# Performance work log

Hardware: AMD Instinct MI355X
Metric: run time of the kernel (lower is better)

## Reference

```python
"""Hybrid decoder trunk: DEPTH layers of
  x += W_o( sig(g_A) * U_A(FoX attention) + sig(g_B) * U_B(short gated conv) )   [parallel gated merge]
  x += memory cross-attention (4 heads) into mem                                  [pre-RMSNorm, QK-norm]
  x += SwiGLU FFN                                                                  [pre-RMSNorm]
Inputs: x (BATCH, SEQ, D_MODEL) f32, mem (BATCH, MEM_TOKENS, D_MODEL) f32, per-layer parameters stacked on a leading DEPTH axis.
Output: (BATCH, SEQ, D_MODEL).
"""
import jax, jax.numpy as jnp
from jax import lax

D_MODEL = 1024
BATCH = 8
SEQ = 2048
DEPTH = 4

FOX_HEAD_DIM = 64
FOX_WIDTH = D_MODEL // 2
N_FOX_HEADS = FOX_WIDTH // FOX_HEAD_DIM
CONV_WIDTH = D_MODEL // 2
CONV_KERNEL = 3
N_MEM_HEADS = 4
MEM_HEAD_DIM = 128
MEM_WIDTH = N_MEM_HEADS * MEM_HEAD_DIM
MEM_TOKENS = 256
D_FF = -(-(8 * D_MODEL) // (3 * 256)) * 256
Q_BLOCK = 128
EPS = 1e-6
IN_SPLITS = (FOX_WIDTH, FOX_WIDTH, FOX_WIDTH, N_FOX_HEADS, CONV_WIDTH, CONV_WIDTH, CONV_WIDTH, D_MODEL, D_MODEL)
IN_WIDTH = sum(IN_SPLITS)


def rmsnorm(x, g):
    xf = x.astype(jnp.float32)
    y = xf * lax.rsqrt(jnp.mean(xf * xf, axis=-1, keepdims=True) + EPS)
    return (y * g.astype(jnp.float32)).astype(x.dtype)


def split_cols(p, sizes):
    out, start = [], 0
    for s in sizes:
        out.append(p[..., start:start + s])
        start += s
    return out


def forgetting_attention(q, k, v, log_f):
    """q,k,v: (B,T,H,hd); log_f: (B,T,H) f32. Causal softmax attention with
    logit[t,s] += sum_{s<j<=t} log f[j], swept in Q_BLOCK-query blocks over the causal key prefix."""
    b, t, h, hd = q.shape
    q = q.transpose(0, 2, 1, 3)
    k = k.transpose(0, 2, 1, 3)
    v = v.transpose(0, 2, 1, 3)
    c = jnp.cumsum(log_f, axis=1).transpose(0, 2, 1)
    scale = hd ** -0.5
    outs = []
    for i in range(t // Q_BLOCK):
        qs, ke = i * Q_BLOCK, (i + 1) * Q_BLOCK
        s = jnp.einsum('bhqd,bhkd->bhqk', q[:, :, qs:ke], k[:, :, :ke],
                       preferred_element_type=jnp.float32) * scale
        s = s + (c[:, :, qs:ke, None] - c[:, :, None, :ke])
        mask = (qs + jnp.arange(Q_BLOCK))[:, None] >= jnp.arange(ke)[None, :]
        p = jax.nn.softmax(jnp.where(mask, s, -jnp.inf), axis=-1).astype(v.dtype)
        outs.append(jnp.einsum('bhqk,bhkd->bhqd', p, v[:, :, :ke]))
    o = jnp.concatenate(outs, axis=2)
    return o.transpose(0, 2, 1, 3).reshape(b, t, h * hd)


def causal_depthwise_conv(z, w):
    """z: (B,T,C); w: (CONV_KERNEL, C); y[t] = sum_i w[i] * z[t - (K-1) + i]."""
    ch = z.shape[-1]
    return lax.conv_general_dilated(
        z, w.astype(z.dtype)[:, None, :], window_strides=(1,),
        padding=[(CONV_KERNEL - 1, 0)], dimension_numbers=('NWC', 'WIO', 'NWC'),
        feature_group_count=ch)


def hybrid_mixer(u, w_in, b_f, q_gain, k_gain, conv_w, w_up_a, w_up_b, w_o):
    b, t, _ = u.shape
    p = u @ w_in
    q, k, v, f_logit, z, gate_b_in, gate_c_in, g_a, g_b = split_cols(p, IN_SPLITS)
    q = rmsnorm(q.reshape(b, t, N_FOX_HEADS, FOX_HEAD_DIM), q_gain)
    k = rmsnorm(k.reshape(b, t, N_FOX_HEADS, FOX_HEAD_DIM), k_gain)
    v = v.reshape(b, t, N_FOX_HEADS, FOX_HEAD_DIM)
    log_f = jax.nn.log_sigmoid(f_logit.astype(jnp.float32) + b_f.astype(jnp.float32))
    a_out = forgetting_attention(q, k, v, log_f)
    c_out = gate_b_in * causal_depthwise_conv(gate_c_in * z, conv_w)
    merged = jax.nn.sigmoid(g_a) * (a_out @ w_up_a) + jax.nn.sigmoid(g_b) * (c_out @ w_up_b)
    return merged @ w_o


def memory_attention(u, mem_n, w_cq, w_ckv, cq_gain, ck_gain, w_co):
    b, t, _ = u.shape
    m = mem_n.shape[1]
    q = rmsnorm((u @ w_cq).reshape(b, t, N_MEM_HEADS, MEM_HEAD_DIM), cq_gain)
    kv = mem_n @ w_ckv
    k = rmsnorm(kv[..., :MEM_WIDTH].reshape(b, m, N_MEM_HEADS, MEM_HEAD_DIM), ck_gain)
    v = kv[..., MEM_WIDTH:].reshape(b, m, N_MEM_HEADS, MEM_HEAD_DIM)
    s = jnp.einsum('bthd,bmhd->bhtm', q, k, preferred_element_type=jnp.float32) * (MEM_HEAD_DIM ** -0.5)
    p = jax.nn.softmax(s, axis=-1).astype(v.dtype)
    o = jnp.einsum('bhtm,bmhd->bthd', p, v).reshape(b, t, MEM_WIDTH)
    return o @ w_co


def swiglu(u, w_gu, w_down):
    gu = u @ w_gu
    return (jax.nn.silu(gu[..., :D_FF]) * gu[..., D_FF:]) @ w_down


def setup_inputs(seed: int = 0) -> dict:
    key = jax.random.key(seed)
    ks = jax.random.split(key, 24)
    L, D = DEPTH, D_MODEL

    def w(k, shape, fan_in):
        return jax.random.normal(k, shape, jnp.float32) * (fan_in ** -0.5)

    def gain(k, shape):
        return 1.0 + 0.05 * jax.random.normal(k, shape, jnp.float32)

    return {
        "x": jax.random.normal(ks[0], (BATCH, SEQ, D), jnp.float32),
        "mem": jax.random.normal(ks[1], (BATCH, MEM_TOKENS, D), jnp.float32),
        "norm_mix": gain(ks[2], (L, D)),
        "w_in": w(ks[3], (L, D, IN_WIDTH), D),
        "b_f": 2.0 + 0.5 * jax.random.normal(ks[4], (L, N_FOX_HEADS), jnp.float32),
        "q_gain": gain(ks[5], (L, FOX_HEAD_DIM)),
        "k_gain": gain(ks[6], (L, FOX_HEAD_DIM)),
        "conv_w": w(ks[7], (L, CONV_KERNEL, CONV_WIDTH), CONV_KERNEL),
        "w_up_a": w(ks[8], (L, FOX_WIDTH, D), FOX_WIDTH),
        "w_up_b": w(ks[9], (L, CONV_WIDTH, D), CONV_WIDTH),
        "w_o": w(ks[10], (L, D, D), 2 * D),
        "norm_mem_q": gain(ks[11], (L, D)),
        "norm_mem_kv": gain(ks[12], (L, D)),
        "w_cq": w(ks[13], (L, D, MEM_WIDTH), D),
        "w_ckv": w(ks[14], (L, D, 2 * MEM_WIDTH), D),
        "cq_gain": gain(ks[15], (L, MEM_HEAD_DIM)),
        "ck_gain": gain(ks[16], (L, MEM_HEAD_DIM)),
        "w_co": w(ks[17], (L, MEM_WIDTH, D), MEM_WIDTH),
        "norm_ffn": gain(ks[18], (L, D)),
        "w_gu": w(ks[19], (L, D, 2 * D_FF), D),
        "w_down": w(ks[20], (L, D_FF, D), D_FF),
    }


def reference(x, mem, norm_mix, w_in, b_f, q_gain, k_gain, conv_w, w_up_a, w_up_b, w_o,
              norm_mem_q, norm_mem_kv, w_cq, w_ckv, cq_gain, ck_gain, w_co,
              norm_ffn, w_gu, w_down):
    h = x
    for l in range(DEPTH):
        h = h + hybrid_mixer(rmsnorm(h, norm_mix[l]), w_in[l], b_f[l], q_gain[l], k_gain[l],
                             conv_w[l], w_up_a[l], w_up_b[l], w_o[l])
        h = h + memory_attention(rmsnorm(h, norm_mem_q[l]), rmsnorm(mem, norm_mem_kv[l]),
                                 w_cq[l], w_ckv[l], cq_gain[l], ck_gain[l], w_co[l])
        h = h + swiglu(rmsnorm(h, norm_ffn[l]), w_gu[l], w_down[l])
    return h
```

## Files before the change

kernel.hip:

```cpp
#include <hip/hip_runtime.h>
#include <hip/hip_cooperative_groups.h>
#include <cstdio>
#include <cstdint>
namespace cg = cooperative_groups;
namespace pg8 {
#define PG8_LAS __attribute__((address_space(3)))
typedef unsigned short bf16_t;
typedef short bf16x8 __attribute__((ext_vector_type(8)));
typedef float f32x4 __attribute__((ext_vector_type(4)));
typedef unsigned u32x4 __attribute__((ext_vector_type(4)));
constexpr int BM = 256, BK = 64, HALF = 128, HTB = HALF * BK * 2  , STAGE_BYTES = 8 * HTB, NXCD = 8, WGM = 8;

__host__ __device__ __forceinline__ int lds_byte(int r, int c) { const int st = (r >> 4) * 2 + (c >> 5), rr = r & 15, cc = c & 31, ob = rr * 64 + cc * 2; return st * 1024 + (ob ^ (((ob >> 9) & 1) << 5)); }
__host__ __device__ __forceinline__ void stage_rc(int b, int& R, int& C) { const int st = b / 1024, sb = b % 1024, swz = sb ^ (((sb >> 9) & 1) << 5); R = (st >> 1) * 16 + swz / 64; C = (st & 1) * 32 + (swz % 64) / 2; }
__host__ __device__ __forceinline__ int perm32(int rho) { const int n = rho >> 4, i = rho & 15; return 8 * (i >> 2) + 4 * n + (i & 3); }

struct Unit { int pm, pn; };
struct Gemm { const bf16_t* A; const bf16_t* Bt; int M, N, K; };

struct StaticOrder {
    int nM, nN, nwg, G, c;
    __host__ __device__ void init(int M, int N, int G_, int c_) { nM = M / BM; nN = N / BM; nwg = nM * nN; G = G_; c = c_; }
    __host__ __device__ bool next(int i, Unit& u) const {
        const long L = (long)i * G + c; if (L >= nwg) return false;
        int wgid = (int)L; { const int q = nwg / NXCD, r = nwg % NXCD, xcd = wgid % NXCD, off = wgid / NXCD; wgid = (xcd < r ? xcd * (q + 1) : r * (q + 1) + (xcd - r) * q) + off; }
        const int nig = WGM * nN, gid = wgid / nig, fm = gid * WGM, gsz = (nM - fm) < WGM ? (nM - fm) : WGM;
        u.pm = fm + ((wgid % nig) % gsz); u.pn = (wgid % nig) / gsz; return true;
    }
    __device__ __forceinline__ void a_ready(const Unit&) const {}
    __device__ __forceinline__ void done(const Unit&) const {}
};

__device__ __forceinline__ unsigned cvt_pk_bf16(float lo, float hi) { unsigned r; asm volatile("v_cvt_pk_bf16_f32 %0, %1, %2" : "=v"(r) : "v"(lo), "v"(hi)); return r; }
__device__ __forceinline__ float bf_lo(unsigned w) { return __uint_as_float(w << 16); }
__device__ __forceinline__ float bf_hi(unsigned w) { return __uint_as_float(w & 0xffff0000u); }
__device__ __forceinline__ u32x4 pack8(const f32x4 v0, const f32x4 v1) { u32x4 w; w.x = cvt_pk_bf16(v0[0], v0[1]); w.y = cvt_pk_bf16(v0[2], v0[3]); w.z = cvt_pk_bf16(v1[0], v1[1]); w.w = cvt_pk_bf16(v1[2], v1[3]); return w; }
__device__ __forceinline__ void unpack8(const u32x4 w, f32x4& v0, f32x4& v1) { v0 = (f32x4){bf_lo(w.x), bf_hi(w.x), bf_lo(w.y), bf_hi(w.y)}; v1 = (f32x4){bf_lo(w.z), bf_hi(w.z), bf_lo(w.w), bf_hi(w.w)}; }
__device__ __forceinline__ float sigmoidf_(float x) { return __builtin_amdgcn_rcpf(1.0f + __builtin_amdgcn_exp2f(-1.4426950408889634f * x)); }

constexpr int MTOK = 16384;
constexpr float QSCALE = 0.125f * 1.4426950408889634f;
constexpr float NEPS = 1e-6f;

struct EpiPlain {
    static constexpr bool PERM = true, AFTER_DRAIN = false;
    bf16_t* O; int ldc;
    __device__ __forceinline__ void operator()(const f32x4 (&acc)[2][2][4][2], const Unit& u, int wr, int wc, int fr, int fq) const {
        const int row0 = u.pm * BM + wr * 64 + fr, col0 = u.pn * BM + wc * 32 + 8 * fq;
#pragma unroll
        for (int ai = 0; ai < 2; ++ai)
#pragma unroll
            for (int m = 0; m < 4; ++m) { bf16_t* rowp = O + (size_t)(row0 + ai * HALF + m * 16) * ldc + col0;
#pragma unroll
                for (int bj = 0; bj < 2; ++bj) *(u32x4*)(rowp + bj * HALF) = pack8(acc[ai][bj][m][0], acc[ai][bj][m][1]); }
    }
};

struct EpiIn {
    static constexpr bool PERM = true, AFTER_DRAIN = false;
    bf16_t* P; const float* qg; const float* kg;
    __device__ __forceinline__ void operator()(const f32x4 (&acc)[2][2][4][2], const Unit& u, int wr, int wc, int fr, int fq) const {
        const int pn = u.pn; int mode, ldc, ct; bf16_t* base;
        if (pn < 12) { const int b = pn >> 1; base = P + (size_t)b * ((size_t)MTOK * 512); ldc = 512; ct = (pn & 1) * 256; mode = (b == 0) ? 1 : (b == 1) ? 2 : 0; }
        else { const int b = (pn - 12) >> 2; base = P + (size_t)6 * MTOK * 512 + (size_t)b * ((size_t)MTOK * 1024); ldc = 1024; ct = ((pn - 12) & 3) * 256; mode = 3; }
        const int row0 = u.pm * BM + wr * 64 + fr, dcol = ct + 64 * wc + 8 * fq;
        f32x4 gv[2][2];
        if (mode == 1 || mode == 2) { const float* g = (mode == 1) ? qg : kg; const float sc = (mode == 1) ? QSCALE : 1.0f;
#pragma unroll
            for (int bj = 0; bj < 2; ++bj)
#pragma unroll
                for (int n = 0; n < 2; ++n) gv[bj][n] = *(const f32x4*)(g + 32 * bj + 8 * fq + 4 * n) * sc; }
#pragma unroll
        for (int ai = 0; ai < 2; ++ai)
#pragma unroll
            for (int m = 0; m < 4; ++m) {
                f32x4 v[2][2];
#pragma unroll
                for (int bj = 0; bj < 2; ++bj)
#pragma unroll
                    for (int n = 0; n < 2; ++n) v[bj][n] = acc[ai][bj][m][n];
                if (mode == 1 || mode == 2) {
                    float ss = 0.f;
#pragma unroll
                    for (int bj = 0; bj < 2; ++bj)
#pragma unroll
                        for (int n = 0; n < 2; ++n) { const f32x4 x = v[bj][n]; ss += (x[0] * x[0] + x[1] * x[1]) + (x[2] * x[2] + x[3] * x[3]); }
                    ss += __shfl_xor(ss, 16); ss += __shfl_xor(ss, 32);
                    const float rs = __builtin_amdgcn_rsqf(ss * (1.0f / 64.0f) + NEPS);
#pragma unroll
                    for (int bj = 0; bj < 2; ++bj)
#pragma unroll
                        for (int n = 0; n < 2; ++n) v[bj][n] = v[bj][n] * rs * gv[bj][n];
                } else if (mode == 3) {
#pragma unroll
                    for (int bj = 0; bj < 2; ++bj)
#pragma unroll
                        for (int n = 0; n < 2; ++n) { f32x4 x = v[bj][n]; x[0] = sigmoidf_(x[0]); x[1] = sigmoidf_(x[1]); x[2] = sigmoidf_(x[2]); x[3] = sigmoidf_(x[3]); v[bj][n] = x; }
                }
                bf16_t* rowp = base + (size_t)(row0 + ai * HALF + m * 16) * ldc + dcol;
#pragma unroll
                for (int bj = 0; bj < 2; ++bj) *(u32x4*)(rowp + 32 * bj) = pack8(v[bj][0], v[bj][1]);
            }
    }
};

template <bool ADD> struct EpiGate {
    static constexpr bool PERM = true, AFTER_DRAIN = false;
    const bf16_t* G; bf16_t* Mg;
    __device__ __forceinline__ void operator()(const f32x4 (&acc)[2][2][4][2], const Unit& u, int wr, int wc, int fr, int fq) const {
        const int row0 = u.pm * BM + wr * 64 + fr, col0 = u.pn * BM + wc * 32 + 8 * fq;
#pragma unroll
        for (int ai = 0; ai < 2; ++ai)
#pragma unroll
            for (int m = 0; m < 4; ++m) { const size_t off = (size_t)(row0 + ai * HALF + m * 16) * 1024 + col0;
#pragma unroll
                for (int bj = 0; bj < 2; ++bj) { f32x4 g0, g1; unpack8(*(const u32x4*)(G + off + bj * HALF), g0, g1);
                    f32x4 r0 = g0 * acc[ai][bj][m][0], r1 = g1 * acc[ai][bj][m][1];
                    if (ADD) { f32x4 p0, p1; unpack8(*(const u32x4*)(Mg + off + bj * HALF), p0, p1); r0 += p0; r1 += p1; }
                    *(u32x4*)(Mg + off + bj * HALF) = pack8(r0, r1); } }
    }
};

struct EpiResid {
    static constexpr bool PERM = false, AFTER_DRAIN = false;
    const float* base; float* out;
    __device__ __forceinline__ void operator()(const f32x4 (&acc)[2][2][4][2], const Unit& u, int wr, int wc, int fr, int fq) const {
        const int row0 = u.pm * BM + wr * 64 + fr, col0 = u.pn * BM + wc * 32 + 4 * fq;
#pragma unroll
        for (int ai = 0; ai < 2; ++ai)
#pragma unroll
            for (int m = 0; m < 4; ++m) { const size_t off = (size_t)(row0 + ai * HALF + m * 16) * 1024 + col0;
#pragma unroll
                for (int bj = 0; bj < 2; ++bj)
#pragma unroll
                    for (int n = 0; n < 2; ++n) { const f32x4 b = *(const f32x4*)(base + off + bj * HALF + n * 16); *(f32x4*)(out + off + bj * HALF + n * 16) = b + acc[ai][bj][m][n]; }
                if (m & 1) asm volatile("" ::: "memory"); }
    }
};

struct EpiSwiglu {
    static constexpr bool PERM = true, AFTER_DRAIN = false;
    bf16_t* O;
    __device__ __forceinline__ void operator()(const f32x4 (&acc)[2][2][4][2], const Unit& u, int wr, int wc, int fr, int fq) const {
        const int row0 = u.pm * BM + wr * 64 + fr, col0 = u.pn * HALF + wc * 32 + 8 * fq;
#pragma unroll
        for (int ai = 0; ai < 2; ++ai)
#pragma unroll
            for (int m = 0; m < 4; ++m) { f32x4 r[2];
#pragma unroll
                for (int n = 0; n < 2; ++n) { const f32x4 g = acc[ai][0][m][n], v = acc[ai][1][m][n];
#pragma unroll
                    for (int e = 0; e < 4; ++e) r[n][e] = g[e] * sigmoidf_(g[e]) * v[e]; }
                *(u32x4*)(O + (size_t)(row0 + ai * HALF + m * 16) * 2816 + col0) = pack8(r[0], r[1]); }
    }
};

template <class Epi, class Sched, bool ALIGN_EPI = false, bool SP2 = false>
__device__ __forceinline__ void gemm_phase(PG8_LAS unsigned char* lds, const Gemm g, const Sched& S, const Epi& E) {
    int tid_ = threadIdx.x; asm volatile("" : "+v"(tid_));
    const int tid = tid_, wid = __builtin_amdgcn_readfirstlane(tid >> 6), lane = tid & 63, wr = wid >> 2, wc = wid & 3, fr = lane & 15, fq = lane >> 4;
    const int K = g.K, nt = K / BK;
    unsigned voffA[2], voffB[2];
#pragma unroll
    for (int i = 0; i < 2; ++i) { int R, C; stage_rc(tid * 16 + i * 8192, R, C); const int Rb = Epi::PERM ? ((R & ~31) + perm32(R & 31)) : R;
        voffA[i] = (unsigned)(R * K + C) * 2u; voffB[i] = (unsigned)(Rb * K + C) * 2u; }
    const size_t kstep = (size_t)(BK * 2);
    const size_t hstep = (size_t)HALF * K * 2;
    const size_t tstep = 2 * hstep;
    const unsigned ldsw = (unsigned)wid * 1024u;
    const int aoff = lds_byte(wr * 64 + fr, fq * 8), boff = lds_byte(wc * 32 + fr, fq * 8);
#define PG8_SA(b, h) (((b) * 2 + (h)) * HTB)
#define PG8_SB(b, h) ((4 + (b) * 2 + (h)) * HTB)
#define PG8_STAGE(bufoff, gbase, voff) do { _Pragma("unroll") for (int _i = 0; _i < 2; ++_i) \
        __builtin_amdgcn_global_load_lds((const unsigned*)((const char*)(gbase) + (voff)[_i]), (PG8_LAS unsigned*)(lds + (bufoff) + ldsw + _i * 8192), 16, 0, 0); } while (0)
#define PG8_LDA(dst, b, h) do { _Pragma("unroll") for (int m = 0; m < 4; ++m) _Pragma("unroll") for (int k = 0; k < 2; ++k) dst[m][k] = *(const PG8_LAS bf16x8*)(lds + PG8_SA(b, h) + aoff + m * 2048 + k * 1024); } while (0)
#define PG8_LDB(dst, b, h) do { _Pragma("unroll") for (int n = 0; n < 2; ++n) _Pragma("unroll") for (int k = 0; k < 2; ++k) dst[n][k] = *(const PG8_LAS bf16x8*)(lds + PG8_SB(b, h) + boff + n * 2048 + k * 1024); } while (0)
#define PG8_MMA(ai, bj, At, Bt) do { __builtin_amdgcn_s_setprio(1); _Pragma("unroll") for (int m = 0; m < 4; ++m) _Pragma("unroll") for (int n = 0; n < 2; ++n) _Pragma("unroll") for (int k = 0; k < 2; ++k) \
        acc[ai][bj][m][n] = __builtin_amdgcn_mfma_f32_16x16x32_bf16(Bt[n][k], At[m][k], acc[ai][bj][m][n], 0, 0, 0); __builtin_amdgcn_s_setprio(0); } while (0)
#define PG8_WAIT_V(n) asm volatile("s_waitcnt vmcnt(" #n ")" ::: "memory")
#define PG8_WAIT_L(n) asm volatile("s_waitcnt lgkmcnt(" #n ")" ::: "memory")
#define PG8_BAR __builtin_amdgcn_s_barrier()
#define PG8_SCHED __builtin_amdgcn_sched_barrier(0)
    Unit cur, nxt; int ui = 0;
    if (!S.next(0, cur)) return;
    f32x4 acc[2][2][4][2];
#pragma unroll
    for (int a = 0; a < 2; ++a)
#pragma unroll
        for (int b = 0; b < 2; ++b)
#pragma unroll
            for (int m = 0; m < 4; ++m)
#pragma unroll
                for (int n = 0; n < 2; ++n) acc[a][b][m][n] = (f32x4){0.f, 0.f, 0.f, 0.f};
    bf16x8 At[4][2], B0[2][2], B1[2][2];
    const char* cA = (const char*)g.A + (size_t)cur.pm * tstep; const char* cB = (const char*)g.Bt + (size_t)cur.pn * tstep;
    S.a_ready(cur);
    if constexpr (SP2) {
        PG8_STAGE(PG8_SB(0, 0), cB, voffB); PG8_STAGE(PG8_SB(0, 1), cB + hstep, voffB); PG8_STAGE(PG8_SA(0, 0), cA, voffA); PG8_STAGE(PG8_SA(0, 1), cA + hstep, voffA);
        if (wr == 1) PG8_BAR;
        PG8_WAIT_V(2); PG8_BAR;
        PG8_STAGE(PG8_SB(1, 0), cB + kstep, voffB); PG8_STAGE(PG8_SA(1, 0), cA + kstep, voffA); PG8_STAGE(PG8_SB(1, 1), cB + hstep + kstep, voffB);
        PG8_WAIT_V(6); PG8_BAR;
    } else {
        PG8_STAGE(PG8_SB(0, 0), cB, voffB); PG8_STAGE(PG8_SA(0, 0), cA, voffA); PG8_STAGE(PG8_SB(0, 1), cB + hstep, voffB); PG8_STAGE(PG8_SA(0, 1), cA + hstep, voffA);
        if (wr == 1) PG8_BAR;
        PG8_WAIT_V(4); PG8_BAR;
        PG8_STAGE(PG8_SB(1, 0), cB + kstep, voffB); PG8_STAGE(PG8_SA(1, 0), cA + kstep, voffA); PG8_STAGE(PG8_SB(1, 1), cB + hstep + kstep, voffB);
        PG8_WAIT_V(6); PG8_BAR;
    }
    for (;;) {
        const bool has_next = S.next(ui + 1, nxt);
        const char* nA = has_next ? (const char*)g.A + (size_t)nxt.pm * tstep : cA; const char* nB = has_next ? (const char*)g.Bt + (size_t)nxt.pn * tstep : cB;
        for (int t = 0; t < nt; t += 2) {
            const bool last = (t == nt - 2);
            const char* a1 = cA + (size_t)(t + 1) * kstep;
            const char* a2 = last ? nA : cA + (size_t)(t + 2) * kstep; const char* b2 = last ? nB : cB + (size_t)(t + 2) * kstep;
            const char* a3 = a2 + kstep; const char* b3 = b2 + kstep;
            if (last && has_next) S.a_ready(nxt);
            if constexpr (SP2) {
            PG8_LDB(B0, 0, 0); PG8_LDB(B1, 0, 1); PG8_SCHED; PG8_LDA(At, 0, 0); PG8_STAGE(PG8_SA(1, 1), a1 + hstep, voffA);
            PG8_WAIT_V(8); PG8_WAIT_L(0); PG8_BAR; PG8_MMA(0, 0, At, B0); PG8_MMA(0, 1, At, B1); PG8_BAR; PG8_SCHED;
            PG8_LDA(At, 0, 1); PG8_STAGE(PG8_SB(0, 0), b2, voffB); PG8_STAGE(PG8_SB(0, 1), b2 + hstep, voffB); PG8_STAGE(PG8_SA(0, 0), a2, voffA);
            PG8_WAIT_V(8); PG8_WAIT_L(0); PG8_BAR; PG8_MMA(1, 0, At, B0); PG8_MMA(1, 1, At, B1); PG8_BAR; PG8_SCHED;
            PG8_LDB(B0, 1, 0); PG8_LDB(B1, 1, 1); PG8_SCHED; PG8_LDA(At, 1, 0); PG8_STAGE(PG8_SA(0, 1), a2 + hstep, voffA);
            PG8_WAIT_V(8); PG8_WAIT_L(0); PG8_BAR; PG8_MMA(0, 0, At, B0); PG8_MMA(0, 1, At, B1); PG8_BAR; PG8_SCHED;
            PG8_LDA(At, 1, 1); PG8_STAGE(PG8_SB(1, 0), b3, voffB); PG8_STAGE(PG8_SB(1, 1), b3 + hstep, voffB); PG8_STAGE(PG8_SA(1, 0), a3, voffA);
            PG8_WAIT_V(8); PG8_WAIT_L(0); PG8_BAR; PG8_MMA(1, 0, At, B0); PG8_MMA(1, 1, At, B1); PG8_BAR; PG8_SCHED;
            } else {
            PG8_LDB(B0, 0, 0); PG8_SCHED; PG8_LDA(At, 0, 0); PG8_STAGE(PG8_SA(1, 1), a1 + hstep, voffA);
            PG8_WAIT_L(8); PG8_BAR; PG8_WAIT_L(0); PG8_MMA(0, 0, At, B0); PG8_BAR; PG8_SCHED;
            PG8_LDB(B1, 0, 1); PG8_STAGE(PG8_SB(0, 0), b2, voffB);
            PG8_BAR; PG8_WAIT_L(0); PG8_MMA(0, 1, At, B1); PG8_BAR;
            PG8_LDA(At, 0, 1); PG8_STAGE(PG8_SA(0, 0), a2, voffA);
            PG8_BAR; PG8_WAIT_L(0); PG8_MMA(1, 0, At, B0); PG8_BAR; PG8_SCHED;
            PG8_STAGE(PG8_SB(0, 1), b2 + hstep, voffB);
            PG8_WAIT_V(6); PG8_BAR; PG8_MMA(1, 1, At, B1); PG8_BAR;
            PG8_LDB(B0, 1, 0); PG8_SCHED; PG8_LDA(At, 1, 0); PG8_STAGE(PG8_SA(0, 1), a2 + hstep, voffA);
            PG8_WAIT_L(8); PG8_BAR; PG8_WAIT_L(0); PG8_MMA(0, 0, At, B0); PG8_BAR; PG8_SCHED;
            PG8_LDB(B1, 1, 1); PG8_STAGE(PG8_SB(1, 0), b3, voffB);
            PG8_BAR; PG8_WAIT_L(0); PG8_MMA(0, 1, At, B1); PG8_BAR;
            PG8_LDA(At, 1, 1); PG8_STAGE(PG8_SA(1, 0), a3, voffA);
            PG8_BAR; PG8_WAIT_L(0); PG8_MMA(1, 0, At, B0); PG8_BAR; PG8_SCHED;
            PG8_STAGE(PG8_SB(1, 1), b3 + hstep, voffB);
            PG8_WAIT_V(6); PG8_BAR; PG8_MMA(1, 1, At, B1); PG8_BAR;
            }
        }
        if constexpr (ALIGN_EPI) { if (wr == 0) PG8_BAR; }
        if constexpr (!Epi::AFTER_DRAIN) { E(acc, cur, wr, wc, fr, fq); S.done(cur); }
        if (!has_next) break;
#pragma unroll
        for (int a = 0; a < 2; ++a)
#pragma unroll
            for (int b = 0; b < 2; ++b)
#pragma unroll
                for (int m = 0; m < 4; ++m)
#pragma unroll
                    for (int n = 0; n < 2; ++n) acc[a][b][m][n] = (f32x4){0.f, 0.f, 0.f, 0.f};
        cur = nxt; cA = nA; cB = nB; ++ui;
        if constexpr (ALIGN_EPI) { if (wr == 1) PG8_BAR; }
    }
    PG8_WAIT_V(0);
    if constexpr (!ALIGN_EPI) { if (wr == 0) PG8_BAR; }
    PG8_BAR;
    if constexpr (Epi::AFTER_DRAIN) { E.fused(acc, cur, wr, wc, fr, fq, lds, wid, lane); S.done(cur); }
#undef PG8_SA
#undef PG8_SB
#undef PG8_STAGE
#undef PG8_LDA
#undef PG8_LDB
#undef PG8_MMA
#undef PG8_WAIT_V
#undef PG8_WAIT_L
#undef PG8_BAR
#undef PG8_SCHED
}
}

#define LAS __attribute__((address_space(3)))
using pg8::bf16_t; using pg8::bf16x8; using pg8::f32x4; using pg8::u32x4;
typedef float f32x16 __attribute__((ext_vector_type(16)));
typedef short v4i16_t __attribute__((ext_vector_type(4)));
typedef unsigned u32x2 __attribute__((ext_vector_type(2)));

constexpr int M = 16384, T = 2048, NBATCH = 8, D = 1024, DEPTH = 4, INW = 5128, NIN = 5120, DFF = 2816, NGU = 5632, MEMT = 256, MROWS = NBATCH * MEMT;
constexpr float LOG2E = 1.4426950408889634f;
constexpr float MSCALE = 0.08838834764831845f * 1.4426950408889634f;
constexpr size_t MiB = 1u << 20;
constexpr size_t WS_LOGF = 1 * MiB;
constexpr size_t WS_CUM = WS_LOGF + 512 * 1024;
constexpr size_t WS_W = 2 * MiB;
constexpr size_t W_IN = 0, W_UA = 5242880, W_UB = 5767168, W_O = 6291456, W_CQ = 7340032, W_CO = 7864320, W_GU = 8388608, W_DN = 14155776, W_LAYER = 17039360;
constexpr size_t WS_U = WS_W + 130 * MiB;
constexpr size_t WS_KVM = WS_U + 32 * MiB;
constexpr size_t WS_P = WS_KVM + 16 * MiB;
constexpr size_t WS_END = WS_P + 160 * MiB;
static_assert(W_LAYER * 2 * 4 == 130 * MiB, "weights");
constexpr size_t P_Q = 0, P_K = 16 * MiB, P_V = 32 * MiB, P_Z = 48 * MiB, P_GB = 64 * MiB, P_GC = 80 * MiB, P_SGA = 96 * MiB, P_SGB = 128 * MiB;
constexpr size_t P_MRG = P_K;
constexpr size_t P_QM = P_Z;
constexpr size_t P_ACT = 0;
constexpr size_t P_MEMHAT = 0;
constexpr size_t P_WCKV = 16 * MiB;
constexpr int LDS_BYTES = 147456;

__device__ __forceinline__ float wave_sum(float v) {
#pragma unroll
    for (int o = 1; o < 64; o <<= 1) v += __shfl_xor(v, o);
    return v;
}
__device__ __forceinline__ unsigned pk2(float lo, float hi) { return pg8::cvt_pk_bf16(lo, hi); }

__device__ __forceinline__ int srcmap(int map, int n) {
    if (map == 1) { const int tile = n >> 8, c = n & 255; const int o = tile * 256 + 64 * ((c >> 5) & 3) + 32 * (c >> 7) + (c & 31); return o >= 1536 ? o + 8 : o; }
    if (map == 2) { const int tile = n >> 8, c = n & 255; return c < 128 ? tile * 128 + c : DFF + tile * 128 + (c - 128); }
    return n;
}
__device__ __forceinline__ void cvt_item(const float* W, int K, int Nsrc, int nblk, bf16_t* dst, int map, const float* gain, LAS float* scr, int item, int lane) {
    const int kb = item / nblk, nb = item % nblk, k0 = 64 * kb, n0 = 64 * nb;
    const int sc = srcmap(map, n0 + lane);
    const float* src = W + (size_t)k0 * Nsrc + sc;
#pragma unroll 8
    for (int i = 0; i < 64; ++i) { float v = src[(size_t)i * Nsrc]; if (gain) v *= gain[k0 + i]; scr[i * 65 + lane] = v; }
    asm volatile("s_waitcnt lgkmcnt(0)" ::: "memory");
    const int c = lane & 7;
#pragma unroll
    for (int j = 0; j < 8; ++j) { const int n = (lane >> 3) + 8 * j; const LAS float* s = scr + (8 * c) * 65 + n;
        u32x4 o; o.x = pk2(s[0], s[65]); o.y = pk2(s[2 * 65], s[3 * 65]); o.z = pk2(s[4 * 65], s[5 * 65]); o.w = pk2(s[6 * 65], s[7 * 65]);
        *(u32x4*)(dst + (size_t)(n0 + n) * K + k0 + 8 * c) = o; }
    asm volatile("s_waitcnt lgkmcnt(0)" ::: "memory");
}
struct CvtJob { const float* W; int K, Nsrc, Ndst, map; bf16_t* dst; const float* gain; };

template <bool FLOGIT>
__device__ __forceinline__ void norm_rows(const float* src, const float* gain, bf16_t* dst, int nrows, int gw, int NGW, int lane, LAS const float* wf, const float* bf, float* logf) {
    f32x4 gv[4];
#pragma unroll
    for (int j = 0; j < 4; ++j) gv[j] = gain ? ((const f32x4*)gain)[lane + 64 * j] : (f32x4){1.f, 1.f, 1.f, 1.f};
    for (int row = gw; row < nrows; row += NGW) {
        const f32x4* xr = (const f32x4*)(src + (size_t)row * D) + lane;
        f32x4 v[4]; float ss = 0.f;
#pragma unroll
        for (int j = 0; j < 4; ++j) { v[j] = xr[64 * j]; ss += (v[j][0] * v[j][0] + v[j][1] * v[j][1]) + (v[j][2] * v[j][2] + v[j][3] * v[j][3]); }
        const float rstd = 1.0f / sqrtf(wave_sum(ss) * (1.0f / D) + 1e-6f);
        u32x2* o8 = (u32x2*)(dst + (size_t)row * D) + lane;
#pragma unroll
        for (int j = 0; j < 4; ++j) { v[j] = v[j] * rstd * gv[j]; u32x2 w; w.x = pk2(v[j][0], v[j][1]); w.y = pk2(v[j][2], v[j][3]); o8[64 * j] = w; }
        if (FLOGIT) {
            float a[8];
#pragma unroll
            for (int i = 0; i < 8; ++i) a[i] = 0.f;
#pragma unroll
            for (int j = 0; j < 4; ++j)
#pragma unroll
                for (int e = 0; e < 4; ++e) { const LAS f32x4* wp = (const LAS f32x4*)(wf + ((j * 4 + e) * 64 + lane) * 8); const f32x4 w0 = wp[0], w1 = wp[1]; const float x = v[j][e];
                    a[0] += x * w0[0]; a[1] += x * w0[1]; a[2] += x * w0[2]; a[3] += x * w0[3]; a[4] += x * w1[0]; a[5] += x * w1[1]; a[6] += x * w1[2]; a[7] += x * w1[3]; }
            float mine = 0.f;
#pragma unroll
            for (int i = 0; i < 8; ++i) { const float s = wave_sum(a[i]); if (lane == i) mine = s; }
            if (lane < 8) { const float x = mine + bf[lane]; logf[(size_t)row * 8 + lane] = fminf(x, 0.f) - log1pf(expf(-fabsf(x))); }
        }
    }
}

__device__ __forceinline__ int crow(int r, int hi) { return (r & 3) + 8 * (r >> 2) + 4 * hi; }
template <int HD, bool FOX>
__device__ __forceinline__ void attn_unit(LAS unsigned char* lds, const bf16_t* Qb, int ldq, const bf16_t* Kb, const bf16_t* Vb, int ldk, bf16_t* Ob, int nkt, int tband, const float* cp, int q0, const float* qgain, const float* kgain) {
    constexpr int KS = HD / 16, DB = HD / 32, NCH = HD / 64, KP = HD * 2 + 16, KBUF = 64 * KP, VBUF = DB * 4096;
    constexpr int OFF_K = 0, OFF_V = 2 * KBUF, OFF_CK = OFF_V + 2 * VBUF, OFF_WS = OFF_CK + 512;
    int tid_ = threadIdx.x; asm volatile("" : "+v"(tid_));
    const int tid = tid_, lane = tid & 63, wid = __builtin_amdgcn_readfirstlane(tid >> 6), r32 = lane & 31, hi = lane >> 5;
    LAS float* wsf = (LAS float*)(lds + OFF_WS) + wid * 64;
    bf16x8 qr[KS];
    { const bf16_t* qrow = Qb + (size_t)(wid * 32 + r32) * ldq + hi * 8;
#pragma unroll
      for (int ks = 0; ks < KS; ++ks) qr[ks] = *(const bf16x8*)(qrow + ks * 16);
      if (!FOX) {
          float ss = 0.f;
#pragma unroll
          for (int ks = 0; ks < KS; ++ks)
#pragma unroll
              for (int e = 0; e < 8; ++e) { const float x = __uint_as_float(((unsigned)(unsigned short)qr[ks][e]) << 16); ss += x * x; }
          ss += __shfl_xor(ss, 32);
          const float rs = MSCALE / sqrtf(ss * (1.0f / HD) + 1e-6f);
#pragma unroll
          for (int ks = 0; ks < KS; ++ks) { const f32x4 g0 = *(const f32x4*)(qgain + ks * 16 + hi * 8), g1 = *(const f32x4*)(qgain + ks * 16 + hi * 8 + 4); u32x4 w;
              float x[8];
#pragma unroll
              for (int e = 0; e < 8; ++e) x[e] = __uint_as_float(((unsigned)(unsigned short)qr[ks][e]) << 16) * rs * (e < 4 ? g0[e & 3] : g1[e & 3]);
              w.x = pk2(x[0], x[1]); w.y = pk2(x[2], x[3]); w.z = pk2(x[4], x[5]); w.w = pk2(x[6], x[7]); qr[ks] = __builtin_bit_cast(bf16x8, w); }
      } }
    const float cq = FOX ? cp[q0 + wid * 32 + r32] : 0.f;
    const int skey = tid >> 3, sch = tid & 7;
    u32x4 kreg[NCH], vreg[NCH]; float ckreg = 0.f;
    f32x4 kg0[NCH], kg1[NCH];
    if (!FOX) {
#pragma unroll
        for (int i = 0; i < NCH; ++i) { kg0[i] = *(const f32x4*)(kgain + (sch + 8 * i) * 8); kg1[i] = *(const f32x4*)(kgain + (sch + 8 * i) * 8 + 4); }
    }
#define ATT_LOAD(t) do { _Pragma("unroll") for (int i_ = 0; i_ < NCH; ++i_) { const size_t go_ = (size_t)((t) * 64 + skey) * ldk + (sch + 8 * i_) * 8; kreg[i_] = *(const u32x4*)(Kb + go_); vreg[i_] = *(const u32x4*)(Vb + go_); } \
        if (FOX && tid < 64) ckreg = cp[(t) * 64 + tid]; } while (0)
#define ATT_STORE(buf) do { \
        if (!FOX) { float ss_ = 0.f; f32x4 a_[NCH][2]; _Pragma("unroll") for (int i_ = 0; i_ < NCH; ++i_) { pg8::unpack8(kreg[i_], a_[i_][0], a_[i_][1]); \
              _Pragma("unroll") for (int h_ = 0; h_ < 2; ++h_) ss_ += (a_[i_][h_][0] * a_[i_][h_][0] + a_[i_][h_][1] * a_[i_][h_][1]) + (a_[i_][h_][2] * a_[i_][h_][2] + a_[i_][h_][3] * a_[i_][h_][3]); } \
            ss_ += __shfl_xor(ss_, 1); ss_ += __shfl_xor(ss_, 2); ss_ += __shfl_xor(ss_, 4); const float rs_ = 1.0f / sqrtf(ss_ * (1.0f / HD) + 1e-6f); \
            _Pragma("unroll") for (int i_ = 0; i_ < NCH; ++i_) kreg[i_] = pg8::pack8(a_[i_][0] * rs_ * kg0[i_], a_[i_][1] * rs_ * kg1[i_]); } \
        _Pragma("unroll") for (int i_ = 0; i_ < NCH; ++i_) { const int c_ = sch + 8 * i_; \
            *(LAS u32x4*)(lds + OFF_K + (buf) * KBUF + skey * KP + c_ * 16) = kreg[i_]; \
            *(LAS u32x4*)(lds + OFF_V + (buf) * VBUF + (c_ >> 2) * 4096 + (skey >> 3) * 512 + (skey & 7) * 64 + (c_ & 3) * 16) = vreg[i_]; } \
        if (FOX && tid < 64) *(LAS float*)(lds + OFF_CK + (buf) * 256 + tid * 4) = ckreg; } while (0)
    float mrun = -INFINITY, lrun = 0.f;
    f32x16 o[DB];
#pragma unroll
    for (int d = 0; d < DB; ++d)
#pragma unroll
        for (int r = 0; r < 16; ++r) o[d][r] = 0.f;
    ATT_LOAD(nkt - 1); ATT_STORE(0);
    __syncthreads();
    const int thi = tband + (wid >> 1);
    const int vlane = ((lane >> 4) & 1) * 32 + (lane & 3) * 8 + (4 * hi + ((lane & 15) >> 2)) * 64;
    for (int it = 0; it < nkt; ++it) {
        const int t = nkt - 1 - it, cur = it & 1;
        if (it + 1 < nkt) ATT_LOAD(t - 1);
        if (!FOX || t <= thi) {
            f32x16 p0, p1;
#pragma unroll
            for (int r = 0; r < 16; ++r) { p0[r] = cq; p1[r] = cq; }
            const LAS unsigned char* kb = lds + OFF_K + cur * KBUF + r32 * KP + hi * 16;
#pragma unroll
            for (int ks = 0; ks < KS; ++ks) { const bf16x8 b0 = *(const LAS bf16x8*)(kb + ks * 32), b1 = *(const LAS bf16x8*)(kb + 32 * KP + ks * 32);
                p0 = __builtin_amdgcn_mfma_f32_32x32x16_bf16(b0, qr[ks], p0, 0, 0, 0); p1 = __builtin_amdgcn_mfma_f32_32x32x16_bf16(b1, qr[ks], p1, 0, 0, 0); }
            if (FOX) {
                const LAS float* ckp = (const LAS float*)(lds + OFF_CK + cur * 256) + 4 * hi;
#pragma unroll
                for (int g = 0; g < 4; ++g) { const f32x4 a = *(const LAS f32x4*)(ckp + 8 * g), b = *(const LAS f32x4*)(ckp + 32 + 8 * g);
#pragma unroll
                    for (int e = 0; e < 4; ++e) { p0[4 * g + e] -= a[e]; p1[4 * g + e] -= b[e]; } }
                if (t == thi) { const int qrel = 32 * (wid & 1) + r32;
#pragma unroll
                    for (int r = 0; r < 16; ++r) { const int kv = crow(r, hi); if (kv > qrel) p0[r] = -INFINITY; if (kv + 32 > qrel) p1[r] = -INFINITY; } }
            }
            float rm = fmaxf(p0[0], p1[0]);
#pragma unroll
            for (int r = 1; r < 16; ++r) rm = fmaxf(rm, fmaxf(p0[r], p1[r]));
            rm = fmaxf(rm, __shfl_xor(rm, 32));
            const float mn = fmaxf(mrun, rm);
            if (__any(mn > mrun)) {
                const float al = __builtin_amdgcn_exp2f(mrun - mn); lrun *= al; mrun = mn;
                if (hi == 0) wsf[r32] = al;
                asm volatile("s_waitcnt lgkmcnt(0)" ::: "memory");
#pragma unroll
                for (int g = 0; g < 4; ++g) { const f32x4 a = *(const LAS f32x4*)(wsf + 8 * g + 4 * hi);
#pragma unroll
                    for (int d = 0; d < DB; ++d)
#pragma unroll
                        for (int e = 0; e < 4; ++e) o[d][4 * g + e] *= a[e]; }
            }
            float sacc = 0.f;
#pragma unroll
            for (int r = 0; r < 16; ++r) { p0[r] = __builtin_amdgcn_exp2f(p0[r] - mrun); p1[r] = __builtin_amdgcn_exp2f(p1[r] - mrun); sacc += p0[r] + p1[r]; }
            lrun += sacc;
            bf16x8 pw[4];
#pragma unroll
            for (int j = 0; j < 2; ++j) { u32x4 w0, w1;
                w0.x = pk2(p0[8 * j + 0], p0[8 * j + 1]); w0.y = pk2(p0[8 * j + 2], p0[8 * j + 3]); w0.z = pk2(p0[8 * j + 4], p0[8 * j + 5]); w0.w = pk2(p0[8 * j + 6], p0[8 * j + 7]);
                w1.x = pk2(p1[8 * j + 0], p1[8 * j + 1]); w1.y = pk2(p1[8 * j + 2], p1[8 * j + 3]); w1.z = pk2(p1[8 * j + 4], p1[8 * j + 5]); w1.w = pk2(p1[8 * j + 6], p1[8 * j + 7]);
                pw[j] = __builtin_bit_cast(bf16x8, w0); pw[2 + j] = __builtin_bit_cast(bf16x8, w1); }
            const LAS unsigned char* vb = lds + OFF_V + cur * VBUF + vlane;
#pragma unroll
            for (int d = 0; d < DB; ++d)
#pragma unroll
                for (int j = 0; j < 4; ++j) {
                    const v4i16_t lo = __builtin_amdgcn_ds_read_tr16_b64_v4i16((LAS v4i16_t*)(vb + d * 4096 + j * 1024));
                    const v4i16_t hh = __builtin_amdgcn_ds_read_tr16_b64_v4i16((LAS v4i16_t*)(vb + d * 4096 + j * 1024 + 512));
                    const bf16x8 vf = (bf16x8){lo[0], lo[1], lo[2], lo[3], hh[0], hh[1], hh[2], hh[3]};
                    o[d] = __builtin_amdgcn_mfma_f32_32x32x16_bf16(pw[j], vf, o[d], 0, 0, 0);
                }
        }
        if (it + 1 < nkt) ATT_STORE(cur ^ 1);
        __syncthreads();
    }
#undef ATT_LOAD
#undef ATT_STORE
    lrun += __shfl_xor(lrun, 32);
    if (hi == 0) wsf[32 + r32] = lrun;
    asm volatile("s_waitcnt lgkmcnt(0)" ::: "memory");
    bf16_t* orow = Ob + (size_t)(wid * 32) * ldq + r32;
#pragma unroll
    for (int g = 0; g < 4; ++g) { const f32x4 lv = *(const LAS f32x4*)(wsf + 32 + 8 * g + 4 * hi);
#pragma unroll
        for (int e = 0; e < 4; ++e) { const float il = 1.0f / lv[e]; const int rr = crow(4 * g + e, hi);
#pragma unroll
            for (int d = 0; d < DB; ++d) orow[(size_t)rr * ldq + d * 32] = (bf16_t)(pk2(o[d][4 * g + e] * il, 0.f) & 0xffffu); } }
}

#define XB_TMO      128
#define XB_XCNT(j)  (256  + 64 * (j))
#define XB_XSUB(j)  (1280 + 64 * (j))
#define XB_XGEN(j)  (2304 + 64 * (j))
#define XB_TOP      3328
#define XB_TOPGEN   3392
#define XCD_BAR_WORDS 3456
#define XB_SPIN_CAP (1u << 18)

__device__ __forceinline__ unsigned xb_ld(unsigned* p)              { return __hip_atomic_load(p, __ATOMIC_RELAXED, __HIP_MEMORY_SCOPE_AGENT); }
__device__ __forceinline__ unsigned xb_add(unsigned* p, unsigned v) { return __hip_atomic_fetch_add(p, v, __ATOMIC_RELAXED, __HIP_MEMORY_SCOPE_AGENT); }
__device__ __forceinline__ unsigned xb_xcc_id() { return (unsigned)__builtin_amdgcn_s_getreg((3 << 11) | 20) & 0xFu; }
#define XB_SPIN(cond, bar) do { unsigned _sp = 0; while (cond) { __builtin_amdgcn_s_sleep(1); \
    if ((++_sp & 255u) == 0u) { if (xb_ld(&(bar)[XB_TMO])) break; if (_sp > XB_SPIN_CAP) { atomicAdd(&(bar)[XB_TMO], 1u); break; } } } } while (0)

struct XcdBarrier {
    unsigned* bar; unsigned x;
    volatile LAS unsigned* st;
};

__device__ __forceinline__ XcdBarrier xcd_barrier_post(unsigned* bar, volatile LAS unsigned* st) {
    XcdBarrier b; b.bar = bar; b.x = xb_xcc_id(); b.st = st;
    if (threadIdx.x == 0) (void)xb_add(&bar[XB_XCNT(b.x)], 1u);
    return b;
}
__device__ __forceinline__ void xcd_barrier_complete(unsigned* bar, unsigned x, unsigned& nloc, unsigned& nx) {
    const unsigned G = gridDim.x * gridDim.y * gridDim.z;
    unsigned sum, cnt, mine, sp = 0u;
    for (;;) {
        sum = 0u; cnt = 0u; mine = 0u;
#pragma unroll
        for (unsigned j = 0; j < 16; ++j) { const unsigned c = xb_ld(&bar[XB_XCNT(j)]); sum += c; cnt += (c > 0u) ? 1u : 0u; mine = (j == x) ? c : mine; }
        if (sum == G) break;
        __builtin_amdgcn_s_sleep(1);
        if ((++sp & 255u) == 0u) { if (xb_ld(&bar[XB_TMO])) break; if (sp > XB_SPIN_CAP) { atomicAdd(&bar[XB_TMO], 1u); break; } }
    }
    nloc = mine > 0u ? mine : 1u; nx = cnt > 0u ? cnt : 1u;
}

__device__ __forceinline__ void xcd_barrier(const XcdBarrier& b) {
    asm volatile("s_waitcnt vmcnt(0)" ::: "memory");
    __syncthreads();
    if (threadIdx.x == 0) {
        unsigned* bar = b.bar;
        __builtin_amdgcn_s_waitcnt(0);
        unsigned nloc = b.st[0], nx = b.st[1];
        if (nloc == 0u) { xcd_barrier_complete(bar, b.x, nloc, nx); b.st[0] = nloc; b.st[1] = nx; }
        const unsigned old = xb_add(&bar[XB_XSUB(b.x)], 1u);
        const unsigned gen = old / nloc;
        if (old + 1u == (gen + 1u) * nloc) {
            __builtin_amdgcn_fence(__ATOMIC_RELEASE, "agent");
            asm volatile("s_waitcnt vmcnt(0)" ::: "memory");
            const unsigned og = xb_add(&bar[XB_TOP], 1u);
            const unsigned tg = og / nx;
            if (og + 1u == (tg + 1u) * nx) xb_add(&bar[XB_TOPGEN], 1u);
            else XB_SPIN(xb_ld(&bar[XB_TOPGEN]) == tg, bar);
            __builtin_amdgcn_fence(__ATOMIC_ACQUIRE, "agent");
            xb_add(&bar[XB_XGEN(b.x)], 1u);
            asm volatile("s_waitcnt vmcnt(0)" ::: "memory");
        } else {
            XB_SPIN(xb_ld(&bar[XB_XGEN(b.x)]) == gen, bar);
            __builtin_amdgcn_fence(__ATOMIC_ACQUIRE, "agent");
            asm volatile("s_waitcnt vmcnt(0)" ::: "memory");
        }
    }
    __syncthreads();
}

#ifndef PH_MASK
#define PH_MASK 0xffff
#endif
#define EN(k) (((PH_MASK) >> (k)) & 1)
#ifndef REP_MASK
#define REP_MASK 0
#endif
#define REPS(k) (1 + (((REP_MASK) >> (k)) & 1))
struct Args { const float* in[21]; float* out; unsigned char* ws; int ph_lo, ph_hi; };
constexpr int N_PHASES = 2 + 12 * DEPTH;

__global__ void __launch_bounds__(512, 2) fwd_kernel(Args args) {
    extern __shared__ __attribute__((aligned(16))) unsigned char lds_raw[];
    LAS unsigned char* lds = (LAS unsigned char*)lds_raw;
    const int wave = __builtin_amdgcn_readfirstlane(threadIdx.x >> 6);
    const int G = gridDim.x, bx = blockIdx.x;
    const int vcu = (G % 8 == 0) ? (bx % 8) * (G / 8) + bx / 8 : bx;
    const int gw = vcu * 8 + wave, NGW = G * 8;
    unsigned char* ws = args.ws;
    const float* x_in = args.in[0]; const float* mem = args.in[1];
    float* hbuf = args.out;
    bf16_t* Wb = (bf16_t*)(ws + WS_W);
    bf16_t* U = (bf16_t*)(ws + WS_U);
    bf16_t* KVM = (bf16_t*)(ws + WS_KVM);
    unsigned char* Pr = ws + WS_P;
    float* logf = (float*)(ws + WS_LOGF);
    float* cum = (float*)(ws + WS_CUM);
    cg::grid_group grid = cg::this_grid();
    volatile LAS unsigned* bst = (volatile LAS unsigned*)(lds + (LDS_BYTES - 64));
    if (threadIdx.x < 16) ((LAS unsigned*)(lds + (LDS_BYTES - 64)))[threadIdx.x] = 0u;
    __syncthreads();
    XcdBarrier xbar = xcd_barrier_post((unsigned*)ws, bst);
    if (args.ph_hi > 100000) grid.sync();

    for (int ph = args.ph_lo; ph < args.ph_hi; ++ph) {
        int tid_ = threadIdx.x; asm volatile("" : "+v"(tid_));
        const int tid = tid_, lane = tid & 63;
        if (ph == 0) { if (EN(0)) {
            LAS float* scr = (LAS float*)lds + wave * (64 * 65);
            int pre = 0;
            for (int l = 0; l < DEPTH; ++l) {
                bf16_t* wl = Wb + (size_t)l * W_LAYER;
                for (int j = 0; j < 9; ++j) {
                    CvtJob jb;
                    switch (j) {
                    case 0: jb = CvtJob{args.in[3] + (size_t)l * D * INW, D, INW, NIN, 1, wl + W_IN, nullptr}; break;
                    case 1: jb = CvtJob{args.in[8] + (size_t)l * 512 * D, 512, D, D, 0, wl + W_UA, nullptr}; break;
                    case 2: jb = CvtJob{args.in[9] + (size_t)l * 512 * D, 512, D, D, 0, wl + W_UB, nullptr}; break;
                    case 3: jb = CvtJob{args.in[10] + (size_t)l * D * D, D, D, D, 0, wl + W_O, nullptr}; break;
                    case 4: jb = CvtJob{args.in[13] + (size_t)l * D * 512, D, 512, 512, 0, wl + W_CQ, nullptr}; break;
                    case 5: jb = CvtJob{args.in[14] + (size_t)l * D * 1024, D, 1024, 1024, 0, (bf16_t*)(Pr + P_WCKV) + (size_t)l * 1024 * D, args.in[12] + (size_t)l * D}; break;
                    case 6: jb = CvtJob{args.in[17] + (size_t)l * 512 * D, 512, D, D, 0, wl + W_CO, nullptr}; break;
                    case 7: jb = CvtJob{args.in[19] + (size_t)l * D * NGU, D, NGU, NGU, 2, wl + W_GU, nullptr}; break;
                    default: jb = CvtJob{args.in[20] + (size_t)l * DFF * D, DFF, D, D, 0, wl + W_DN, nullptr}; break;
                    }
                    const int nblk = jb.Ndst / 64, nitems = (jb.K / 64) * nblk;
                    int start = (gw - pre % NGW + NGW) % NGW;
                    for (int it = start; it < nitems; it += NGW) cvt_item(jb.W, jb.K, jb.Nsrc, nblk, jb.dst, jb.map, jb.gain, scr, it, lane);
                    pre += nitems;
                }
            }
            norm_rows<false>(mem, nullptr, (bf16_t*)(Pr + P_MEMHAT), MROWS, gw, NGW, lane, nullptr, nullptr, nullptr); }
        } else if (ph == 1) { if (EN(1)) {
            pg8::Gemm g{(const bf16_t*)(Pr + P_MEMHAT), (const bf16_t*)(Pr + P_WCKV), MROWS, 4096, D}; pg8::StaticOrder S; S.init(MROWS, 4096, G, bx);
            pg8::EpiPlain E{KVM, 4096};
            for (int rep = 0; rep < REPS(1); ++rep) pg8::gemm_phase<pg8::EpiPlain, pg8::StaticOrder, true, true>(lds, g, S, E); }
        } else {
            const int l = (ph - 2) / 12, sp = (ph - 2) % 12;
            const bf16_t* wl = Wb + (size_t)l * W_LAYER;
            const float* hin = (l == 0 && sp <= 4) ? x_in : hbuf;
            if (sp == 0 || sp == 5 || sp == 9) { if (EN(2)) for (int rep = 0; rep < REPS(2); ++rep) {
                if (sp == 0) {
                    const float* wf_src = args.in[3] + (size_t)l * D * INW + 1536;
                    LAS float* wf = (LAS float*)lds;
                    for (int i = tid; i < 1024 * 8; i += 512) { const int k = i >> 3, c = i & 7; const int j = k >> 8, ln = (k & 255) >> 2, e = k & 3; wf[((j * 4 + e) * 64 + ln) * 8 + c] = wf_src[(size_t)k * INW + c]; }
                    __syncthreads();
                    norm_rows<true>(hin, args.in[2] + (size_t)l * D, U, M, gw, NGW, lane, wf, args.in[4] + l * 8, logf);
                    __syncthreads();
                } else {
                    norm_rows<false>(hin, (sp == 5 ? args.in[11] : args.in[18]) + (size_t)l * D, U, M, gw, NGW, lane, nullptr, nullptr, nullptr);
                } }
            } else if (sp == 1) { if (EN(3)) {
                if (bx < NBATCH) {
                    const float* src = logf + ((size_t)bx * T + 32 * lane) * 8 + wave;
                    float xs[32]; float run = 0.f;
#pragma unroll
                    for (int i = 0; i < 32; ++i) { run += src[i * 8]; xs[i] = run; }
                    float inc = run;
#pragma unroll
                    for (int o = 1; o < 64; o <<= 1) { const float y = __shfl_up(inc, o); if (lane >= o) inc += y; }
                    const float excl = inc - run;
                    float* dstc = cum + ((size_t)(bx * 8 + wave)) * T + 32 * lane;
#pragma unroll
                    for (int i = 0; i < 32; ++i) dstc[i] = (excl + xs[i]) * LOG2E;
                }
                pg8::Gemm g{U, wl + W_IN, M, NIN, D}; pg8::StaticOrder S; S.init(M, NIN, G, bx);
                pg8::EpiIn E{(bf16_t*)Pr, args.in[5] + l * 64, args.in[6] + l * 64};
                for (int rep = 0; rep < REPS(3); ++rep) pg8::gemm_phase<pg8::EpiIn, pg8::StaticOrder, true, true>(lds, g, S, E); }
            } else if (sp == 2) { if (EN(4)) {
                bf16_t* Qb = (bf16_t*)(Pr + P_Q); const bf16_t* Kb = (const bf16_t*)(Pr + P_K); const bf16_t* Vb = (const bf16_t*)(Pr + P_V);
                for (int rep = 0; rep < REPS(4); ++rep)
                for (int v = vcu; v < 256; v += G) {
                    const int bh = v >> 2, s = v & 3, b = bh >> 3, h = bh & 7;
                    for (int half = 0; half < 2; ++half) {
                        const int qb = half ? 7 - s : s;
                        const size_t rb = (size_t)b * T;
                        attn_unit<64, true>(lds, Qb + (rb + qb * 256) * 512 + h * 64, 512, Kb + rb * 512 + h * 64, Vb + rb * 512 + h * 64, 512, (rep + 1 < REPS(4) ? U : Qb) + (rb + qb * 256) * 512 + h * 64,
                                            4 * (qb + 1), 4 * qb, cum + (size_t)bh * T, qb * 256, nullptr, nullptr);
                    }
                }
                {
                    const bf16_t* Zb = (const bf16_t*)(Pr + P_Z); bf16_t* GBb = (bf16_t*)(Pr + P_GB); const bf16_t* GCb = (const bf16_t*)(Pr + P_GC);
                    const float* cw = args.in[7] + (size_t)l * 3 * 512 + lane * 8;
                    f32x4 w0a = *(const f32x4*)(cw), w0b = *(const f32x4*)(cw + 4), w1a = *(const f32x4*)(cw + 512), w1b = *(const f32x4*)(cw + 516), w2a = *(const f32x4*)(cw + 1024), w2b = *(const f32x4*)(cw + 1028);
                    for (int item = gw; item < M / 8; item += NGW) {
                        const int r0 = item * 8; const size_t eo = (size_t)r0 * 512 + lane * 8;
                        f32x4 xm2a = {0.f, 0.f, 0.f, 0.f}, xm2b = xm2a, xm1a = xm2a, xm1b = xm2a;
                        if ((r0 & (T - 1)) != 0) { f32x4 za, zb, ca, cb;
                            pg8::unpack8(*(const u32x4*)(Zb + eo - 1024), za, zb); pg8::unpack8(*(const u32x4*)(GCb + eo - 1024), ca, cb); xm2a = za * ca; xm2b = zb * cb;
                            pg8::unpack8(*(const u32x4*)(Zb + eo - 512), za, zb); pg8::unpack8(*(const u32x4*)(GCb + eo - 512), ca, cb); xm1a = za * ca; xm1b = zb * cb; }
#pragma unroll
                        for (int i = 0; i < 8; ++i) { f32x4 za, zb, ca, cb, ga, gb2;
                            pg8::unpack8(*(const u32x4*)(Zb + eo + i * 512), za, zb); pg8::unpack8(*(const u32x4*)(GCb + eo + i * 512), ca, cb); pg8::unpack8(*(const u32x4*)(GBb + eo + i * 512), ga, gb2);
                            const f32x4 xa = za * ca, xb = zb * cb;
                            const f32x4 ya = ga * (w0a * xm2a + w1a * xm1a + w2a * xa), yb = gb2 * (w0b * xm2b + w1b * xm1b + w2b * xb);
                            *(u32x4*)(GBb + eo + i * 512) = pg8::pack8(ya, yb);
                            xm2a = xm1a; xm2b = xm1b; xm1a = xa; xm1b = xb; }
                    }
                } }
            } else if (sp == 3) { if (EN(5)) for (int rep = 0; rep < REPS(5); ++rep) {
                pg8::StaticOrder S; S.init(M, D, G, bx);
                { pg8::Gemm g{(const bf16_t*)(Pr + P_Q), wl + W_UA, M, D, 512}; pg8::EpiGate<false> E{(const bf16_t*)(Pr + P_SGA), (bf16_t*)(Pr + P_MRG)};
                  pg8::gemm_phase<pg8::EpiGate<false>, pg8::StaticOrder, true, true>(lds, g, S, E); }
                { pg8::Gemm g{(const bf16_t*)(Pr + P_GB), wl + W_UB, M, D, 512}; pg8::EpiGate<true> E{(const bf16_t*)(Pr + P_SGB), (bf16_t*)(Pr + P_MRG)};
                  pg8::gemm_phase<pg8::EpiGate<true>, pg8::StaticOrder, true, true>(lds, g, S, E); } }
            } else if (sp == 4) { if (EN(6)) {
                pg8::Gemm g{(const bf16_t*)(Pr + P_MRG), wl + W_O, M, D, D}; pg8::StaticOrder S; S.init(M, D, G, bx);
                for (int rep = 0; rep < REPS(6); ++rep) { pg8::EpiResid E{hin, rep + 1 < REPS(6) ? (float*)(Pr + P_SGA) : hbuf};
                pg8::gemm_phase<pg8::EpiResid, pg8::StaticOrder, true, true>(lds, g, S, E); } }
            } else if (sp == 6) { if (EN(7)) {
                pg8::Gemm g{U, wl + W_CQ, M, 512, D}; pg8::StaticOrder S; S.init(M, 512, G, bx);
                pg8::EpiPlain E{(bf16_t*)(Pr + P_QM), 512};
                for (int rep = 0; rep < REPS(7); ++rep) pg8::gemm_phase<pg8::EpiPlain, pg8::StaticOrder, true, true>(lds, g, S, E); }
            } else if (sp == 7) { if (EN(8)) {
                bf16_t* Qm = (bf16_t*)(Pr + P_QM);
                for (int rep = 0; rep < REPS(8); ++rep)
                for (int v = vcu; v < 256; v += G) {
                    const int b = v >> 5, h = (v >> 3) & 3, qb = v & 7;
                    const bf16_t* Kb = KVM + (size_t)b * MEMT * 4096 + l * 1024 + h * 128;
                    bf16_t* qp = Qm + ((size_t)b * T + qb * 256) * 512 + h * 128;
                    attn_unit<128, false>(lds, qp, 512, Kb, Kb + 512, 4096, (rep + 1 < REPS(8)) ? U + (qp - Qm) : qp, 4, 0, nullptr, 0, args.in[15] + l * 128, args.in[16] + l * 128);
                } }
            } else if (sp == 8) { if (EN(6)) {
                pg8::Gemm g{(const bf16_t*)(Pr + P_QM), wl + W_CO, M, D, 512}; pg8::StaticOrder S; S.init(M, D, G, bx);
                for (int rep = 0; rep < REPS(6); ++rep) { pg8::EpiResid E{hbuf, rep + 1 < REPS(6) ? (float*)(Pr + P_SGA) : hbuf};
                pg8::gemm_phase<pg8::EpiResid, pg8::StaticOrder, true, true>(lds, g, S, E); } }
            } else if (sp == 10) { if (EN(9)) {
                pg8::Gemm g{U, wl + W_GU, M, NGU, D}; pg8::StaticOrder S; S.init(M, NGU, G, bx);
                pg8::EpiSwiglu E{(bf16_t*)(Pr + P_ACT)};
                for (int rep = 0; rep < REPS(9); ++rep) pg8::gemm_phase<pg8::EpiSwiglu, pg8::StaticOrder, true, true>(lds, g, S, E); }
            } else { if (EN(6)) {
                pg8::Gemm g{(const bf16_t*)(Pr + P_ACT), wl + W_DN, M, D, DFF}; pg8::StaticOrder S; S.init(M, D, G, bx);
                for (int rep = 0; rep < REPS(6); ++rep) { pg8::EpiResid E{hbuf, rep + 1 < REPS(6) ? (float*)(Pr + P_SGA) : hbuf};
                pg8::gemm_phase<pg8::EpiResid, pg8::StaticOrder, true, true>(lds, g, S, E); } }
            }
        }
        if (ph + 1 < args.ph_hi) { xcd_barrier(xbar); if (REPS(10) > 1) xcd_barrier(xbar); }
    }
}

#ifndef MK_ONE_LAUNCH
#define MK_ONE_LAUNCH 1
#endif
extern "C" void kernel_launch(void* const* d_in, const int* in_sizes, int n_in, void* d_out, int out_size, void* d_ws, size_t ws_size, hipStream_t stream) {
    static int grid = 0;
    if (grid == 0) {
        if (n_in != 21 || out_size != M * D || ws_size < WS_END) { fprintf(stderr, "kernel_launch: unexpected shapes (n_in %d, out %d, ws %zu)\n", n_in, out_size, ws_size); grid = -1; return; }
        if (hipFuncSetAttribute((const void*)fwd_kernel, hipFuncAttributeMaxDynamicSharedMemorySize, LDS_BYTES) != hipSuccess) { fprintf(stderr, "kernel_launch: hipFuncSetAttribute failed\n"); grid = -1; return; }
        int dev = 0, cus = 0, per_cu = 0;
        hipGetDevice(&dev); hipDeviceGetAttribute(&cus, hipDeviceAttributeMultiprocessorCount, dev);
        hipOccupancyMaxActiveBlocksPerMultiprocessor(&per_cu, (const void*)fwd_kernel, 512, LDS_BYTES);
        (void)hipGetLastError();
        if (per_cu < 1) per_cu = 1;
        grid = cus;
        if (grid > 256) grid = 256;
    }
    if (grid < 0) return;
    if (hipMemsetAsync(d_ws, 0, 65536, stream) != hipSuccess) { fprintf(stderr, "kernel_launch: memset of the barrier words failed\n"); return; }
    Args a{};
    for (int i = 0; i < 21; ++i) a.in[i] = (const float*)d_in[i];
    a.out = (float*)d_out; a.ws = (unsigned char*)d_ws;
#if MK_ONE_LAUNCH
    a.ph_lo = 0; a.ph_hi = N_PHASES;
    void* kargs[] = {&a};
    hipError_t e = hipLaunchCooperativeKernel((const void*)fwd_kernel, dim3(grid), dim3(512), kargs, LDS_BYTES, stream);
    if (e != hipSuccess) fprintf(stderr, "cooperative launch failed: %s (grid %d)\n", hipGetErrorString(e), grid);
#else
    for (int ph = 0; ph < N_PHASES; ++ph) { a.ph_lo = ph; a.ph_hi = ph + 1; hipLaunchKernelGGL(fwd_kernel, dim3(grid), dim3(512), LDS_BYTES, stream, a); }
#endif
}
```

Before: 3.448 ms.

## Fold RMSNorm into GEMM epilogues via per-row sum-of-squares partials and bf16 residual

Residual epilogues now write a bf16 copy of the hidden state and per-tile partial sums of squares. Downstream GEMM epilogues (input projection, memory Q, SwiGLU) apply the row rstd from those partials, and the norm gains are folded into the converted weights. This removes the separate rmsnorm passes and their barriers. It also reworks the forget-gate logit computation, moves the cumsum into LDS per block, vectorizes weight conversion and widens conv items. The risks are more reduction traffic in epilogues and bf16 rounding of the residual stream.

```diff
diff --git a/kernel.hip b/kernel.hip
--- a/kernel.hip
+++ b/kernel.hip
@@ -31,6 +31,7 @@
     __device__ __forceinline__ void done(const Unit&) const {}
 };
 
+typedef unsigned u32x2 __attribute__((ext_vector_type(2)));
 __device__ __forceinline__ unsigned cvt_pk_bf16(float lo, float hi) { unsigned r; asm volatile("v_cvt_pk_bf16_f32 %0, %1, %2" : "=v"(r) : "v"(lo), "v"(hi)); return r; }
 __device__ __forceinline__ float bf_lo(unsigned w) { return __uint_as_float(w << 16); }
 __device__ __forceinline__ float bf_hi(unsigned w) { return __uint_as_float(w & 0xffff0000u); }
@@ -42,23 +43,25 @@
 constexpr float QSCALE = 0.125f * 1.4426950408889634f;
 constexpr float NEPS = 1e-6f;
 
+__device__ __forceinline__ float row_rstd(const float* ssp, int row) { const f32x4* p = (const f32x4*)(ssp + (size_t)row * 16); const f32x4 a = (p[0] + p[1]) + (p[2] + p[3]); return __builtin_amdgcn_rsqf(((a[0] + a[1]) + (a[2] + a[3])) * (1.0f / 1024.0f) + NEPS); }
+
 struct EpiPlain {
     static constexpr bool PERM = true, AFTER_DRAIN = false;
-    bf16_t* O; int ldc;
+    bf16_t* O; int ldc; const float* ssp;
     __device__ __forceinline__ void operator()(const f32x4 (&acc)[2][2][4][2], const Unit& u, int wr, int wc, int fr, int fq) const {
         const int row0 = u.pm * BM + wr * 64 + fr, col0 = u.pn * BM + wc * 32 + 8 * fq;
 #pragma unroll
         for (int ai = 0; ai < 2; ++ai)
 #pragma unroll
-            for (int m = 0; m < 4; ++m) { bf16_t* rowp = O + (size_t)(row0 + ai * HALF + m * 16) * ldc + col0;
-#pragma unroll
-                for (int bj = 0; bj < 2; ++bj) *(u32x4*)(rowp + bj * HALF) = pack8(acc[ai][bj][m][0], acc[ai][bj][m][1]); }
+            for (int m = 0; m < 4; ++m) { const int row = row0 + ai * HALF + m * 16; bf16_t* rowp = O + (size_t)row * ldc + col0; const float rs = ssp ? row_rstd(ssp, row) : 1.0f;
+#pragma unroll
+                for (int bj = 0; bj < 2; ++bj) *(u32x4*)(rowp + bj * HALF) = pack8(acc[ai][bj][m][0] * rs, acc[ai][bj][m][1] * rs); }
     }
 };
 
 struct EpiIn {
     static constexpr bool PERM = true, AFTER_DRAIN = false;
-    bf16_t* P; const float* qg; const float* kg;
+    bf16_t* P; const float* qg; const float* kg; const float* ssp;
     __device__ __forceinline__ void operator()(const f32x4 (&acc)[2][2][4][2], const Unit& u, int wr, int wc, int fr, int fq) const {
         const int pn = u.pn; int mode, ldc, ct; bf16_t* base;
         if (pn < 12) { const int b = pn >> 1; base = P + (size_t)b * ((size_t)MTOK * 512); ldc = 512; ct = (pn & 1) * 256; mode = (b == 0) ? 1 : (b == 1) ? 2 : 0; }
@@ -74,11 +77,11 @@
         for (int ai = 0; ai < 2; ++ai)
 #pragma unroll
             for (int m = 0; m < 4; ++m) {
-                f32x4 v[2][2];
+                f32x4 v[2][2]; const float rsr = row_rstd(ssp, row0 + ai * HALF + m * 16);
 #pragma unroll
                 for (int bj = 0; bj < 2; ++bj)
 #pragma unroll
-                    for (int n = 0; n < 2; ++n) v[bj][n] = acc[ai][bj][m][n];
+                    for (int n = 0; n < 2; ++n) v[bj][n] = acc[ai][bj][m][n] * rsr;
                 if (mode == 1 || mode == 2) {
                     float ss = 0.f;
 #pragma unroll
@@ -122,33 +125,38 @@
 };
 
 struct EpiResid {
-    static constexpr bool PERM = false, AFTER_DRAIN = false;
-    const float* base; float* out;
+    static constexpr bool PERM = true, AFTER_DRAIN = false;
+    const float* basef; float* outf; bf16_t* HB; float* ssp;
     __device__ __forceinline__ void operator()(const f32x4 (&acc)[2][2][4][2], const Unit& u, int wr, int wc, int fr, int fq) const {
-        const int row0 = u.pm * BM + wr * 64 + fr, col0 = u.pn * BM + wc * 32 + 4 * fq;
+        const int row0 = u.pm * BM + wr * 64 + fr, col0 = u.pn * BM + wc * 32 + 8 * fq;
 #pragma unroll
         for (int ai = 0; ai < 2; ++ai)
 #pragma unroll
-            for (int m = 0; m < 4; ++m) { const size_t off = (size_t)(row0 + ai * HALF + m * 16) * 1024 + col0;
-#pragma unroll
-                for (int bj = 0; bj < 2; ++bj)
-#pragma unroll
-                    for (int n = 0; n < 2; ++n) { const f32x4 b = *(const f32x4*)(base + off + bj * HALF + n * 16); *(f32x4*)(out + off + bj * HALF + n * 16) = b + acc[ai][bj][m][n]; }
+            for (int m = 0; m < 4; ++m) { const int row = row0 + ai * HALF + m * 16; const size_t off = (size_t)row * 1024 + col0; float ss = 0.f;
+#pragma unroll
+                for (int bj = 0; bj < 2; ++bj) { f32x4 b0, b1;
+                    if (basef) { b0 = *(const f32x4*)(basef + off + bj * HALF); b1 = *(const f32x4*)(basef + off + bj * HALF + 4); } else unpack8(*(const u32x4*)(HB + off + bj * HALF), b0, b1);
+                    const f32x4 o0 = b0 + acc[ai][bj][m][0], o1 = b1 + acc[ai][bj][m][1];
+                    if (outf) { *(f32x4*)(outf + off + bj * HALF) = o0; *(f32x4*)(outf + off + bj * HALF + 4) = o1; }
+                    ss += ((o0[0] * o0[0] + o0[1] * o0[1]) + (o0[2] * o0[2] + o0[3] * o0[3])) + ((o1[0] * o1[0] + o1[1] * o1[1]) + (o1[2] * o1[2] + o1[3] * o1[3]));
+                    *(u32x4*)(HB + off + bj * HALF) = pack8(o0, o1); }
+                ss += __shfl_xor(ss, 16); ss += __shfl_xor(ss, 32);
+                if (fq == 0) ssp[(size_t)row * 16 + u.pn * 4 + wc] = ss;
                 if (m & 1) asm volatile("" ::: "memory"); }
     }
 };
 
 struct EpiSwiglu {
     static constexpr bool PERM = true, AFTER_DRAIN = false;
-    bf16_t* O;
+    bf16_t* O; const float* ssp;
     __device__ __forceinline__ void operator()(const f32x4 (&acc)[2][2][4][2], const Unit& u, int wr, int wc, int fr, int fq) const {
         const int row0 = u.pm * BM + wr * 64 + fr, col0 = u.pn * HALF + wc * 32 + 8 * fq;
 #pragma unroll
         for (int ai = 0; ai < 2; ++ai)
 #pragma unroll
-            for (int m = 0; m < 4; ++m) { f32x4 r[2];
-#pragma unroll
-                for (int n = 0; n < 2; ++n) { const f32x4 g = acc[ai][0][m][n], v = acc[ai][1][m][n];
+            for (int m = 0; m < 4; ++m) { f32x4 r[2]; const float rs = row_rstd(ssp, row0 + ai * HALF + m * 16);
+#pragma unroll
+                for (int n = 0; n < 2; ++n) { const f32x4 g = acc[ai][0][m][n] * rs, v = acc[ai][1][m][n] * rs;
 #pragma unroll
                     for (int e = 0; e < 4; ++e) r[n][e] = g[e] * sigmoidf_(g[e]) * v[e]; }
                 *(u32x4*)(O + (size_t)(row0 + ai * HALF + m * 16) * 2816 + col0) = pack8(r[0], r[1]); }
@@ -293,7 +301,8 @@
 constexpr size_t WS_U = WS_W + 130 * MiB;
 constexpr size_t WS_KVM = WS_U + 32 * MiB;
 constexpr size_t WS_P = WS_KVM + 16 * MiB;
-constexpr size_t WS_END = WS_P + 160 * MiB;
+constexpr size_t WS_SSP = WS_P + 160 * MiB;
+constexpr size_t WS_END = WS_SSP + 1 * MiB;
 static_assert(W_LAYER * 2 * 4 == 130 * MiB, "weights");
 constexpr size_t P_Q = 0, P_K = 16 * MiB, P_V = 32 * MiB, P_Z = 48 * MiB, P_GB = 64 * MiB, P_GC = 80 * MiB, P_SGA = 96 * MiB, P_SGB = 128 * MiB;
 constexpr size_t P_MRG = P_K;
@@ -317,10 +326,18 @@
 }
 __device__ __forceinline__ void cvt_item(const float* W, int K, int Nsrc, int nblk, bf16_t* dst, int map, const float* gain, LAS float* scr, int item, int lane) {
     const int kb = item / nblk, nb = item % nblk, k0 = 64 * kb, n0 = 64 * nb;
-    const int sc = srcmap(map, n0 + lane);
-    const float* src = W + (size_t)k0 * Nsrc + sc;
-#pragma unroll 8
-    for (int i = 0; i < 64; ++i) { float v = src[(size_t)i * Nsrc]; if (gain) v *= gain[k0 + i]; scr[i * 65 + lane] = v; }
+    const int nc = (lane & 15) * 4, kr = lane >> 4;
+    const int sc = srcmap(map, n0 + nc);
+    const float* src = W + (size_t)(k0 + kr) * Nsrc + sc;
+    f32x4 v[16];
+#pragma unroll
+    for (int i = 0; i < 16; ++i) v[i] = *(const f32x4*)(src + (size_t)(4 * i) * Nsrc);
+    if (gain) {
+#pragma unroll
+        for (int i = 0; i < 16; ++i) v[i] = v[i] * gain[k0 + kr + 4 * i];
+    }
+#pragma unroll
+    for (int i = 0; i < 16; ++i) { LAS float* p = scr + (kr + 4 * i) * 65 + nc; p[0] = v[i][0]; p[1] = v[i][1]; p[2] = v[i][2]; p[3] = v[i][3]; }
     asm volatile("s_waitcnt lgkmcnt(0)" ::: "memory");
     const int c = lane & 7;
 #pragma unroll
@@ -331,40 +348,71 @@
 }
 struct CvtJob { const float* W; int K, Nsrc, Ndst, map; bf16_t* dst; const float* gain; };
 
-template <bool FLOGIT>
-__device__ __forceinline__ void norm_rows(const float* src, const float* gain, bf16_t* dst, int nrows, int gw, int NGW, int lane, LAS const float* wf, const float* bf, float* logf) {
-    f32x4 gv[4];
-#pragma unroll
-    for (int j = 0; j < 4; ++j) gv[j] = gain ? ((const f32x4*)gain)[lane + 64 * j] : (f32x4){1.f, 1.f, 1.f, 1.f};
+template <bool RAW>
+__device__ __forceinline__ void norm_rows(const float* src, bf16_t* dst, float* ssp, int nrows, int gw, int NGW, int lane) {
     for (int row = gw; row < nrows; row += NGW) {
         const f32x4* xr = (const f32x4*)(src + (size_t)row * D) + lane;
         f32x4 v[4]; float ss = 0.f;
 #pragma unroll
         for (int j = 0; j < 4; ++j) { v[j] = xr[64 * j]; ss += (v[j][0] * v[j][0] + v[j][1] * v[j][1]) + (v[j][2] * v[j][2] + v[j][3] * v[j][3]); }
-        const float rstd = 1.0f / sqrtf(wave_sum(ss) * (1.0f / D) + 1e-6f);
+        ss = wave_sum(ss);
+        const float rstd = RAW ? 1.0f : 1.0f / sqrtf(ss * (1.0f / D) + 1e-6f);
         u32x2* o8 = (u32x2*)(dst + (size_t)row * D) + lane;
 #pragma unroll
-        for (int j = 0; j < 4; ++j) { v[j] = v[j] * rstd * gv[j]; u32x2 w; w.x = pk2(v[j][0], v[j][1]); w.y = pk2(v[j][2], v[j][3]); o8[64 * j] = w; }
-        if (FLOGIT) {
+        for (int j = 0; j < 4; ++j) { v[j] = v[j] * rstd; u32x2 w; w.x = pk2(v[j][0], v[j][1]); w.y = pk2(v[j][2], v[j][3]); o8[64 * j] = w; }
+        if (RAW && lane < 16) ssp[(size_t)row * 16 + lane] = (lane == 0) ? ss : 0.f;
+    }
+}
+__device__ __forceinline__ void logf_rows(const bf16_t* HB, const float* ssp, LAS const float* wf, const float* bf, float* logf, int gw, int NGW, int lane) {
+    for (int row0 = gw; row0 < M; row0 += 4 * NGW) {
+        u32x4 hv[4][2]; float rsv[4];
+#pragma unroll
+        for (int r = 0; r < 4; ++r) { const int row = row0 + r * NGW; const int rr = row < M ? row : gw; const u32x4* hp = (const u32x4*)(HB + (size_t)rr * D + lane * 16); hv[r][0] = hp[0]; hv[r][1] = hp[1]; rsv[r] = pg8::row_rstd(ssp, rr); }
+#pragma unroll
+        for (int r = 0; r < 4; ++r) {
+            const int row = row0 + r * NGW;
+            f32x4 x[4]; pg8::unpack8(hv[r][0], x[0], x[1]); pg8::unpack8(hv[r][1], x[2], x[3]);
             float a[8];
 #pragma unroll
             for (int i = 0; i < 8; ++i) a[i] = 0.f;
 #pragma unroll
-            for (int j = 0; j < 4; ++j)
-#pragma unroll
-                for (int e = 0; e < 4; ++e) { const LAS f32x4* wp = (const LAS f32x4*)(wf + ((j * 4 + e) * 64 + lane) * 8); const f32x4 w0 = wp[0], w1 = wp[1]; const float x = v[j][e];
-                    a[0] += x * w0[0]; a[1] += x * w0[1]; a[2] += x * w0[2]; a[3] += x * w0[3]; a[4] += x * w1[0]; a[5] += x * w1[1]; a[6] += x * w1[2]; a[7] += x * w1[3]; }
-            float mine = 0.f;
-#pragma unroll
-            for (int i = 0; i < 8; ++i) { const float s = wave_sum(a[i]); if (lane == i) mine = s; }
-            if (lane < 8) { const float x = mine + bf[lane]; logf[(size_t)row * 8 + lane] = fminf(x, 0.f) - log1pf(expf(-fabsf(x))); }
+            for (int e = 0; e < 16; ++e) { const LAS f32x4* wp = (const LAS f32x4*)(wf + (e * 64 + lane) * 8); const f32x4 w0 = wp[0], w1 = wp[1]; const float xv = x[e >> 2][e & 3];
+                a[0] += xv * w0[0]; a[1] += xv * w0[1]; a[2] += xv * w0[2]; a[3] += xv * w0[3]; a[4] += xv * w1[0]; a[5] += xv * w1[1]; a[6] += xv * w1[2]; a[7] += xv * w1[3]; }
+            float b4[4], b2[2], b1;
+            { const bool hi_ = (lane & 32) != 0;
+#pragma unroll
+              for (int i = 0; i < 4; ++i) { const float snd = hi_ ? a[i] : a[i + 4]; const float kp = hi_ ? a[i + 4] : a[i]; b4[i] = kp + __shfl_xor(snd, 32); } }
+            { const bool hi_ = (lane & 16) != 0;
+#pragma unroll
+              for (int i = 0; i < 2; ++i) { const float snd = hi_ ? b4[i] : b4[i + 2]; const float kp = hi_ ? b4[i + 2] : b4[i]; b2[i] = kp + __shfl_xor(snd, 16); } }
+            { const bool hi_ = (lane & 8) != 0; const float snd = hi_ ? b2[0] : b2[1]; const float kp = hi_ ? b2[1] : b2[0]; b1 = kp + __shfl_xor(snd, 8); }
+            b1 += __shfl_xor(b1, 4); b1 += __shfl_xor(b1, 2); b1 += __shfl_xor(b1, 1);
+            if ((lane & 7) == 0 && row < M) { const int hh = lane >> 3; const float xx = b1 * rsv[r] + bf[hh]; logf[(size_t)row * 8 + hh] = fminf(xx, 0.f) - log1pf(expf(-fabsf(xx))); }
         }
     }
+}
+constexpr int LDS_CUM = 65536;
+__device__ __forceinline__ void block_cumsum(LAS unsigned char* lds, const float* logf, int b, int h, int tid, int lane, int wave) {
+    LAS float* cl = (LAS float*)(lds + LDS_CUM); LAS float* wt = (LAS float*)(lds + LDS_CUM + 8192);
+    __syncthreads();
+    const float* src = logf + ((size_t)b * T + 4 * tid) * 8 + h;
+    const float s0 = src[0], s1 = s0 + src[8], s2 = s1 + src[16], s3 = s2 + src[24];
+    float inc = s3;
+#pragma unroll
+    for (int o = 1; o < 64; o <<= 1) { const float y = __shfl_up(inc, o); if (lane >= o) inc += y; }
+    if (lane == 63) wt[wave] = inc;
+    __syncthreads();
+    float pre = 0.f;
+#pragma unroll
+    for (int w = 0; w < 8; ++w) { const float x = wt[w]; if (w < wave) pre += x; }
+    const float base = pre + inc - s3;
+    *(LAS f32x4*)(cl + 4 * tid) = (f32x4){(base + s0) * LOG2E, (base + s1) * LOG2E, (base + s2) * LOG2E, (base + s3) * LOG2E};
+    __syncthreads();
 }
 
 __device__ __forceinline__ int crow(int r, int hi) { return (r & 3) + 8 * (r >> 2) + 4 * hi; }
 template <int HD, bool FOX>
-__device__ __forceinline__ void attn_unit(LAS unsigned char* lds, const bf16_t* Qb, int ldq, const bf16_t* Kb, const bf16_t* Vb, int ldk, bf16_t* Ob, int nkt, int tband, const float* cp, int q0, const float* qgain, const float* kgain) {
+__device__ __forceinline__ void attn_unit(LAS unsigned char* lds, const bf16_t* Qb, int ldq, const bf16_t* Kb, const bf16_t* Vb, int ldk, bf16_t* Ob, int nkt, int tband, const LAS float* cp, int q0, const float* qgain, const float* kgain) {
     constexpr int KS = HD / 16, DB = HD / 32, NCH = HD / 64, KP = HD * 2 + 16, KBUF = 64 * KP, VBUF = DB * 4096;
     constexpr int OFF_K = 0, OFF_V = 2 * KBUF, OFF_CK = OFF_V + 2 * VBUF, OFF_WS = OFF_CK + 512;
     int tid_ = threadIdx.x; asm volatile("" : "+v"(tid_));
@@ -391,14 +439,13 @@
       } }
     const float cq = FOX ? cp[q0 + wid * 32 + r32] : 0.f;
     const int skey = tid >> 3, sch = tid & 7;
-    u32x4 kreg[NCH], vreg[NCH]; float ckreg = 0.f;
+    u32x4 kreg[NCH], vreg[NCH];
     f32x4 kg0[NCH], kg1[NCH];
     if (!FOX) {
 #pragma unroll
         for (int i = 0; i < NCH; ++i) { kg0[i] = *(const f32x4*)(kgain + (sch + 8 * i) * 8); kg1[i] = *(const f32x4*)(kgain + (sch + 8 * i) * 8 + 4); }
     }
-#define ATT_LOAD(t) do { _Pragma("unroll") for (int i_ = 0; i_ < NCH; ++i_) { const size_t go_ = (size_t)((t) * 64 + skey) * ldk + (sch + 8 * i_) * 8; kreg[i_] = *(const u32x4*)(Kb + go_); vreg[i_] = *(const u32x4*)(Vb + go_); } \
-        if (FOX && tid < 64) ckreg = cp[(t) * 64 + tid]; } while (0)
+#define ATT_LOAD(t) do { _Pragma("unroll") for (int i_ = 0; i_ < NCH; ++i_) { const size_t go_ = (size_t)((t) * 64 + skey) * ldk + (sch + 8 * i_) * 8; kreg[i_] = *(const u32x4*)(Kb + go_); vreg[i_] = *(const u32x4*)(Vb + go_); } } while (0)
 #define ATT_STORE(buf) do { \
         if (!FOX) { float ss_ = 0.f; f32x4 a_[NCH][2]; _Pragma("unroll") for (int i_ = 0; i_ < NCH; ++i_) { pg8::unpack8(kreg[i_], a_[i_][0], a_[i_][1]); \
               _Pragma("unroll") for (int h_ = 0; h_ < 2; ++h_) ss_ += (a_[i_][h_][0] * a_[i_][h_][0] + a_[i_][h_][1] * a_[i_][h_][1]) + (a_[i_][h_][2] * a_[i_][h_][2] + a_[i_][h_][3] * a_[i_][h_][3]); } \
@@ -406,8 +453,7 @@
             _Pragma("unroll") for (int i_ = 0; i_ < NCH; ++i_) kreg[i_] = pg8::pack8(a_[i_][0] * rs_ * kg0[i_], a_[i_][1] * rs_ * kg1[i_]); } \
         _Pragma("unroll") for (int i_ = 0; i_ < NCH; ++i_) { const int c_ = sch + 8 * i_; \
             *(LAS u32x4*)(lds + OFF_K + (buf) * KBUF + skey * KP + c_ * 16) = kreg[i_]; \
-            *(LAS u32x4*)(lds + OFF_V + (buf) * VBUF + (c_ >> 2) * 4096 + (skey >> 3) * 512 + (skey & 7) * 64 + (c_ & 3) * 16) = vreg[i_]; } \
-        if (FOX && tid < 64) *(LAS float*)(lds + OFF_CK + (buf) * 256 + tid * 4) = ckreg; } while (0)
+            *(LAS u32x4*)(lds + OFF_V + (buf) * VBUF + (c_ >> 2) * 4096 + (skey >> 3) * 512 + (skey & 7) * 64 + (c_ & 3) * 16) = vreg[i_]; } } while (0)
     float mrun = -INFINITY, lrun = 0.f;
     f32x16 o[DB];
 #pragma unroll
@@ -430,7 +476,7 @@
             for (int ks = 0; ks < KS; ++ks) { const bf16x8 b0 = *(const LAS bf16x8*)(kb + ks * 32), b1 = *(const LAS bf16x8*)(kb + 32 * KP + ks * 32);
                 p0 = __builtin_amdgcn_mfma_f32_32x32x16_bf16(b0, qr[ks], p0, 0, 0, 0); p1 = __builtin_amdgcn_mfma_f32_32x32x16_bf16(b1, qr[ks], p1, 0, 0, 0); }
             if (FOX) {
-                const LAS float* ckp = (const LAS float*)(lds + OFF_CK + cur * 256) + 4 * hi;
+                const LAS float* ckp = cp + t * 64 + 4 * hi;
 #pragma unroll
                 for (int g = 0; g < 4; ++g) { const f32x4 a = *(const LAS f32x4*)(ckp + 8 * g), b = *(const LAS f32x4*)(ckp + 32 + 8 * g);
 #pragma unroll
@@ -570,7 +616,7 @@
 #endif
 #define REPS(k) (1 + (((REP_MASK) >> (k)) & 1))
 struct Args { const float* in[21]; float* out; unsigned char* ws; int ph_lo, ph_hi; };
-constexpr int N_PHASES = 2 + 12 * DEPTH;
+constexpr int N_PHASES = 2 + 9 * DEPTH;
 
 __global__ void __launch_bounds__(512, 2) fwd_kernel(Args args) {
     extern __shared__ __attribute__((aligned(16))) unsigned char lds_raw[];
@@ -583,11 +629,11 @@
     const float* x_in = args.in[0]; const float* mem = args.in[1];
     float* hbuf = args.out;
     bf16_t* Wb = (bf16_t*)(ws + WS_W);
-    bf16_t* U = (bf16_t*)(ws + WS_U);
+    bf16_t* HB = (bf16_t*)(ws + WS_U);
     bf16_t* KVM = (bf16_t*)(ws + WS_KVM);
     unsigned char* Pr = ws + WS_P;
     float* logf = (float*)(ws + WS_LOGF);
-    float* cum = (float*)(ws + WS_CUM);
+    float* ssp = (float*)(ws + WS_SSP);
     cg::grid_group grid = cg::this_grid();
     volatile LAS unsigned* bst = (volatile LAS unsigned*)(lds + (LDS_BYTES - 64));
     if (threadIdx.x < 16) ((LAS unsigned*)(lds + (LDS_BYTES - 64)))[threadIdx.x] = 0u;
@@ -598,22 +644,23 @@
     for (int ph = args.ph_lo; ph < args.ph_hi; ++ph) {
         int tid_ = threadIdx.x; asm volatile("" : "+v"(tid_));
         const int tid = tid_, lane = tid & 63;
-        if (ph == 0) { if (EN(0)) {
+        if (ph == 0) {
             LAS float* scr = (LAS float*)lds + wave * (64 * 65);
             int pre = 0;
+            for (int rep = 0; rep < REPS(0); ++rep)
             for (int l = 0; l < DEPTH; ++l) {
                 bf16_t* wl = Wb + (size_t)l * W_LAYER;
                 for (int j = 0; j < 9; ++j) {
                     CvtJob jb;
                     switch (j) {
-                    case 0: jb = CvtJob{args.in[3] + (size_t)l * D * INW, D, INW, NIN, 1, wl + W_IN, nullptr}; break;
+                    case 0: jb = CvtJob{args.in[3] + (size_t)l * D * INW, D, INW, NIN, 1, wl + W_IN, args.in[2] + (size_t)l * D}; break;
                     case 1: jb = CvtJob{args.in[8] + (size_t)l * 512 * D, 512, D, D, 0, wl + W_UA, nullptr}; break;
                     case 2: jb = CvtJob{args.in[9] + (size_t)l * 512 * D, 512, D, D, 0, wl + W_UB, nullptr}; break;
                     case 3: jb = CvtJob{args.in[10] + (size_t)l * D * D, D, D, D, 0, wl + W_O, nullptr}; break;
-                    case 4: jb = CvtJob{args.in[13] + (size_t)l * D * 512, D, 512, 512, 0, wl + W_CQ, nullptr}; break;
+                    case 4: jb = CvtJob{args.in[13] + (size_t)l * D * 512, D, 512, 512, 0, wl + W_CQ, args.in[11] + (size_t)l * D}; break;
                     case 5: jb = CvtJob{args.in[14] + (size_t)l * D * 1024, D, 1024, 1024, 0, (bf16_t*)(Pr + P_WCKV) + (size_t)l * 1024 * D, args.in[12] + (size_t)l * D}; break;
                     case 6: jb = CvtJob{args.in[17] + (size_t)l * 512 * D, 512, D, D, 0, wl + W_CO, nullptr}; break;
-                    case 7: jb = CvtJob{args.in[19] + (size_t)l * D * NGU, D, NGU, NGU, 2, wl + W_GU, nullptr}; break;
+                    case 7: jb = CvtJob{args.in[19] + (size_t)l * D * NGU, D, NGU, NGU, 2, wl + W_GU, args.in[18] + (size_t)l * D}; break;
                     default: jb = CvtJob{args.in[20] + (size_t)l * DFF * D, DFF, D, D, 0, wl + W_DN, nullptr}; break;
                     }
                     const int nblk = jb.Ndst / 64, nitems = (jb.K / 64) * nblk;
@@ -622,109 +669,94 @@
                     pre += nitems;
                 }
             }
-            norm_rows<false>(mem, nullptr, (bf16_t*)(Pr + P_MEMHAT), MROWS, gw, NGW, lane, nullptr, nullptr, nullptr); }
-        } else if (ph == 1) { if (EN(1)) {
+            norm_rows<false>(mem, (bf16_t*)(Pr + P_MEMHAT), nullptr, MROWS, gw, NGW, lane);
+            norm_rows<true>(x_in, HB, ssp, M, gw, NGW, lane);
+        } else if (ph == 1) {
             pg8::Gemm g{(const bf16_t*)(Pr + P_MEMHAT), (const bf16_t*)(Pr + P_WCKV), MROWS, 4096, D}; pg8::StaticOrder S; S.init(MROWS, 4096, G, bx);
-            pg8::EpiPlain E{KVM, 4096};
-            for (int rep = 0; rep < REPS(1); ++rep) pg8::gemm_phase<pg8::EpiPlain, pg8::StaticOrder, true, true>(lds, g, S, E); }
+            pg8::EpiPlain E{KVM, 4096, nullptr};
+            for (int rep = 0; rep < REPS(1); ++rep) pg8::gemm_phase<pg8::EpiPlain, pg8::StaticOrder, true, true>(lds, g, S, E);
         } else {
-            const int l = (ph - 2) / 12, sp = (ph - 2) % 12;
+            const int l = (ph - 2) / 9, sp = (ph - 2) % 9;
             const bf16_t* wl = Wb + (size_t)l * W_LAYER;
-            const float* hin = (l == 0 && sp <= 4) ? x_in : hbuf;
-            if (sp == 0 || sp == 5 || sp == 9) { if (EN(2)) for (int rep = 0; rep < REPS(2); ++rep) {
-                if (sp == 0) {
-                    const float* wf_src = args.in[3] + (size_t)l * D * INW + 1536;
-                    LAS float* wf = (LAS float*)lds;
-                    for (int i = tid; i < 1024 * 8; i += 512) { const int k = i >> 3, c = i & 7; const int j = k >> 8, ln = (k & 255) >> 2, e = k & 3; wf[((j * 4 + e) * 64 + ln) * 8 + c] = wf_src[(size_t)k * INW + c]; }
-                    __syncthreads();
-                    norm_rows<true>(hin, args.in[2] + (size_t)l * D, U, M, gw, NGW, lane, wf, args.in[4] + l * 8, logf);
-                    __syncthreads();
-                } else {
-                    norm_rows<false>(hin, (sp == 5 ? args.in[11] : args.in[18]) + (size_t)l * D, U, M, gw, NGW, lane, nullptr, nullptr, nullptr);
-                } }
-            } else if (sp == 1) { if (EN(3)) {
-                if (bx < NBATCH) {
-                    const float* src = logf + ((size_t)bx * T + 32 * lane) * 8 + wave;
-                    float xs[32]; float run = 0.f;
-#pragma unroll
-                    for (int i = 0; i < 32; ++i) { run += src[i * 8]; xs[i] = run; }
-                    float inc = run;
-#pragma unroll
-                    for (int o = 1; o < 64; o <<= 1) { const float y = __shfl_up(inc, o); if (lane >= o) inc += y; }
-                    const float excl = inc - run;
-                    float* dstc = cum + ((size_t)(bx * 8 + wave)) * T + 32 * lane;
-#pragma unroll
-                    for (int i = 0; i < 32; ++i) dstc[i] = (excl + xs[i]) * LOG2E;
-                }
-                pg8::Gemm g{U, wl + W_IN, M, NIN, D}; pg8::StaticOrder S; S.init(M, NIN, G, bx);
-                pg8::EpiIn E{(bf16_t*)Pr, args.in[5] + l * 64, args.in[6] + l * 64};
-                for (int rep = 0; rep < REPS(3); ++rep) pg8::gemm_phase<pg8::EpiIn, pg8::StaticOrder, true, true>(lds, g, S, E); }
-            } else if (sp == 2) { if (EN(4)) {
+            if (sp == 0) {
+                { const float* wf_src = args.in[3] + (size_t)l * D * INW + 1536; const float* gmix = args.in[2] + (size_t)l * D;
+                  LAS float* wf = (LAS float*)lds;
+                  for (int i = tid; i < 1024 * 8; i += 512) { const int k = i >> 3, c = i & 7; wf[((k & 15) * 64 + (k >> 4)) * 8 + c] = wf_src[(size_t)k * INW + c] * gmix[k]; }
+                  __syncthreads();
+                  for (int rep = 0; rep < REPS(12); ++rep) logf_rows(HB, ssp, wf, args.in[4] + l * 8, logf, gw, NGW, lane);
+                  __syncthreads(); }
+                pg8::Gemm g{HB, wl + W_IN, M, NIN, D}; pg8::StaticOrder S; S.init(M, NIN, G, bx);
+                pg8::EpiIn E{(bf16_t*)Pr, args.in[5] + l * 64, args.in[6] + l * 64, ssp};
+                for (int rep = 0; rep < REPS(3); ++rep) pg8::gemm_phase<pg8::EpiIn, pg8::StaticOrder, true, true>(lds, g, S, E);
+            } else if (sp == 1) {
                 bf16_t* Qb = (bf16_t*)(Pr + P_Q); const bf16_t* Kb = (const bf16_t*)(Pr + P_K); const bf16_t* Vb = (const bf16_t*)(Pr + P_V);
                 for (int rep = 0; rep < REPS(4); ++rep)
                 for (int v = vcu; v < 256; v += G) {
                     const int bh = v >> 2, s = v & 3, b = bh >> 3, h = bh & 7;
+                    block_cumsum(lds, logf, b, h, tid, lane, wave);
                     for (int half = 0; half < 2; ++half) {
                         const int qb = half ? 7 - s : s;
                         const size_t rb = (size_t)b * T;
-                        attn_unit<64, true>(lds, Qb + (rb + qb * 256) * 512 + h * 64, 512, Kb + rb * 512 + h * 64, Vb + rb * 512 + h * 64, 512, (rep + 1 < REPS(4) ? U : Qb) + (rb + qb * 256) * 512 + h * 64,
-                                            4 * (qb + 1), 4 * qb, cum + (size_t)bh * T, qb * 256, nullptr, nullptr);
+                        attn_unit<64, true>(lds, Qb + (rb + qb * 256) * 512 + h * 64, 512, Kb + rb * 512 + h * 64, Vb + rb * 512 + h * 64, 512, (rep + 1 < REPS(4) ? HB : Qb) + (rb + qb * 256) * 512 + h * 64,
+                                            4 * (qb + 1), 4 * qb, (const LAS float*)(lds + LDS_CUM), qb * 256, nullptr, nullptr);
                     }
                 }
                 {
                     const bf16_t* Zb = (const bf16_t*)(Pr + P_Z); bf16_t* GBb = (bf16_t*)(Pr + P_GB); const bf16_t* GCb = (const bf16_t*)(Pr + P_GC);
                     const float* cw = args.in[7] + (size_t)l * 3 * 512 + lane * 8;
                     f32x4 w0a = *(const f32x4*)(cw), w0b = *(const f32x4*)(cw + 4), w1a = *(const f32x4*)(cw + 512), w1b = *(const f32x4*)(cw + 516), w2a = *(const f32x4*)(cw + 1024), w2b = *(const f32x4*)(cw + 1028);
-                    for (int item = gw; item < M / 8; item += NGW) {
-                        const int r0 = item * 8; const size_t eo = (size_t)r0 * 512 + lane * 8;
-                        f32x4 xm2a = {0.f, 0.f, 0.f, 0.f}, xm2b = xm2a, xm1a = xm2a, xm1b = xm2a;
-                        if ((r0 & (T - 1)) != 0) { f32x4 za, zb, ca, cb;
-                            pg8::unpack8(*(const u32x4*)(Zb + eo - 1024), za, zb); pg8::unpack8(*(const u32x4*)(GCb + eo - 1024), ca, cb); xm2a = za * ca; xm2b = zb * cb;
-                            pg8::unpack8(*(const u32x4*)(Zb + eo - 512), za, zb); pg8::unpack8(*(const u32x4*)(GCb + eo - 512), ca, cb); xm1a = za * ca; xm1b = zb * cb; }
-#pragma unroll
-                        for (int i = 0; i < 8; ++i) { f32x4 za, zb, ca, cb, ga, gb2;
-                            pg8::unpack8(*(const u32x4*)(Zb + eo + i * 512), za, zb); pg8::unpack8(*(const u32x4*)(GCb + eo + i * 512), ca, cb); pg8::unpack8(*(const u32x4*)(GBb + eo + i * 512), ga, gb2);
-                            const f32x4 xa = za * ca, xb = zb * cb;
-                            const f32x4 ya = ga * (w0a * xm2a + w1a * xm1a + w2a * xa), yb = gb2 * (w0b * xm2b + w1b * xm1b + w2b * xb);
-                            *(u32x4*)(GBb + eo + i * 512) = pg8::pack8(ya, yb);
-                            xm2a = xm1a; xm2b = xm1b; xm1a = xa; xm1b = xb; }
+                    for (int rep = 0; rep < REPS(11); ++rep)
+                    for (int item = gw; item < M / 4; item += NGW) {
+                        const int r0 = item * 4; const size_t eo = (size_t)r0 * 512 + lane * 8;
+                        const bool head = (r0 & (T - 1)) == 0;
+                        u32x4 zr[6], cr[6], gr[4];
+#pragma unroll
+                        for (int i = 0; i < 6; ++i) { const size_t o = (head && i < 2) ? eo : eo + (size_t)(i - 2) * 512; zr[i] = *(const u32x4*)(Zb + o); cr[i] = *(const u32x4*)(GCb + o); }
+#pragma unroll
+                        for (int i = 0; i < 4; ++i) gr[i] = *(const u32x4*)(GBb + eo + i * 512);
+                        f32x4 xa[6], xb[6];
+#pragma unroll
+                        for (int i = 0; i < 6; ++i) { f32x4 za, zb, ca, cb; pg8::unpack8(zr[i], za, zb); pg8::unpack8(cr[i], ca, cb); xa[i] = za * ca; xb[i] = zb * cb;
+                            if (head && i < 2) { xa[i] = (f32x4){0.f, 0.f, 0.f, 0.f}; xb[i] = xa[i]; } }
+#pragma unroll
+                        for (int i = 0; i < 4; ++i) { f32x4 ga, gb2; pg8::unpack8(gr[i], ga, gb2);
+                            const f32x4 ya = ga * (w0a * xa[i] + w1a * xa[i + 1] + w2a * xa[i + 2]), yb = gb2 * (w0b * xb[i] + w1b * xb[i + 1] + w2b * xb[i + 2]);
+                            *(u32x4*)((rep + 1 < REPS(11) ? HB : GBb) + eo + i * 512) = pg8::pack8(ya, yb); }
                     }
-                } }
-            } else if (sp == 3) { if (EN(5)) for (int rep = 0; rep < REPS(5); ++rep) {
+                }
+            } else if (sp == 2) {
+                for (int rep = 0; rep < REPS(5); ++rep) {
                 pg8::StaticOrder S; S.init(M, D, G, bx);
                 { pg8::Gemm g{(const bf16_t*)(Pr + P_Q), wl + W_UA, M, D, 512}; pg8::EpiGate<false> E{(const bf16_t*)(Pr + P_SGA), (bf16_t*)(Pr + P_MRG)};
                   pg8::gemm_phase<pg8::EpiGate<false>, pg8::StaticOrder, true, true>(lds, g, S, E); }
                 { pg8::Gemm g{(const bf16_t*)(Pr + P_GB), wl + W_UB, M, D, 512}; pg8::EpiGate<true> E{(const bf16_t*)(Pr + P_SGB), (bf16_t*)(Pr + P_MRG)};
                   pg8::gemm_phase<pg8::EpiGate<true>, pg8::StaticOrder, true, true>(lds, g, S, E); } }
-            } else if (sp == 4) { if (EN(6)) {
-                pg8::Gemm g{(const bf16_t*)(Pr + P_MRG), wl + W_O, M, D, D}; pg8::StaticOrder S; S.init(M, D, G, bx);
-                for (int rep = 0; rep < REPS(6); ++rep) { pg8::EpiResid E{hin, rep + 1 < REPS(6) ? (float*)(Pr + P_SGA) : hbuf};
-                pg8::gemm_phase<pg8::EpiResid, pg8::StaticOrder, true, true>(lds, g, S, E); } }
-            } else if (sp == 6) { if (EN(7)) {
-                pg8::Gemm g{U, wl + W_CQ, M, 512, D}; pg8::StaticOrder S; S.init(M, 512, G, bx);
-                pg8::EpiPlain E{(bf16_t*)(Pr + P_QM), 512};
-                for (int rep = 0; rep < REPS(7); ++rep) pg8::gemm_phase<pg8::EpiPlain, pg8::StaticOrder, true, true>(lds, g, S, E); }
-            } else if (sp == 7) { if (EN(8)) {
+            } else if (sp == 3 || sp == 6 || sp == 8) {
+                const bf16_t* A = (const bf16_t*)(Pr + (sp == 3 ? P_MRG : sp == 6 ? P_QM : P_ACT));
+                const bf16_t* Bt = wl + (sp == 3 ? W_O : sp == 6 ? W_CO : W_DN);
+                const int K = (sp == 3) ? D : (sp == 6) ? 512 : DFF;
+                const float* basef = (l == 0 && sp == 3) ? x_in : nullptr;
+                float* outf = (l == DEPTH - 1 && sp == 8) ? hbuf : nullptr;
+                pg8::Gemm g{A, Bt, M, D, K}; pg8::StaticOrder S; S.init(M, D, G, bx);
+                { pg8::EpiResid E{basef, outf, HB, ssp};
+                pg8::gemm_phase<pg8::EpiResid, pg8::StaticOrder, true, true>(lds, g, S, E); }
+            } else if (sp == 4) {
+                pg8::Gemm g{HB, wl + W_CQ, M, 512, D}; pg8::StaticOrder S; S.init(M, 512, G, bx);
+                pg8::EpiPlain E{(bf16_t*)(Pr + P_QM), 512, ssp};
+                for (int rep = 0; rep < REPS(7); ++rep) pg8::gemm_phase<pg8::EpiPlain, pg8::StaticOrder, true, true>(lds, g, S, E);
+            } else if (sp == 5) {
                 bf16_t* Qm = (bf16_t*)(Pr + P_QM);
                 for (int rep = 0; rep < REPS(8); ++rep)
                 for (int v = vcu; v < 256; v += G) {
                     const int b = v >> 5, h = (v >> 3) & 3, qb = v & 7;
                     const bf16_t* Kb = KVM + (size_t)b * MEMT * 4096 + l * 1024 + h * 128;
                     bf16_t* qp = Qm + ((size_t)b * T + qb * 256) * 512 + h * 128;
-                    attn_unit<128, false>(lds, qp, 512, Kb, Kb + 512, 4096, (rep + 1 < REPS(8)) ? U + (qp - Qm) : qp, 4, 0, nullptr, 0, args.in[15] + l * 128, args.in[16] + l * 128);
-                } }
-            } else if (sp == 8) { if (EN(6)) {
-                pg8::Gemm g{(const bf16_t*)(Pr + P_QM), wl + W_CO, M, D, 512}; pg8::StaticOrder S; S.init(M, D, G, bx);
-                for (int rep = 0; rep < REPS(6); ++rep) { pg8::EpiResid E{hbuf, rep + 1 < REPS(6) ? (float*)(Pr + P_SGA) : hbuf};
-                pg8::gemm_phase<pg8::EpiResid, pg8::StaticOrder, true, true>(lds, g, S, E); } }
-            } else if (sp == 10) { if (EN(9)) {
-                pg8::Gemm g{U, wl + W_GU, M, NGU, D}; pg8::StaticOrder S; S.init(M, NGU, G, bx);
-                pg8::EpiSwiglu E{(bf16_t*)(Pr + P_ACT)};
-                for (int rep = 0; rep < REPS(9); ++rep) pg8::gemm_phase<pg8::EpiSwiglu, pg8::StaticOrder, true, true>(lds, g, S, E); }
-            } else { if (EN(6)) {
-                pg8::Gemm g{(const bf16_t*)(Pr + P_ACT), wl + W_DN, M, D, DFF}; pg8::StaticOrder S; S.init(M, D, G, bx);
-                for (int rep = 0; rep < REPS(6); ++rep) { pg8::EpiResid E{hbuf, rep + 1 < REPS(6) ? (float*)(Pr + P_SGA) : hbuf};
-                pg8::gemm_phase<pg8::EpiResid, pg8::StaticOrder, true, true>(lds, g, S, E); } }
+                    attn_unit<128, false>(lds, qp, 512, Kb, Kb + 512, 4096, (rep + 1 < REPS(8)) ? (bf16_t*)(Pr + P_SGA) + (qp - Qm) : qp, 4, 0, (const LAS float*)nullptr, 0, args.in[15] + l * 128, args.in[16] + l * 128);
+                }
+            } else {
+                pg8::Gemm g{HB, wl + W_GU, M, NGU, D}; pg8::StaticOrder S; S.init(M, NGU, G, bx);
+                pg8::EpiSwiglu E{(bf16_t*)(Pr + P_ACT), ssp};
+                for (int rep = 0; rep < REPS(9); ++rep) pg8::gemm_phase<pg8::EpiSwiglu, pg8::StaticOrder, true, true>(lds, g, S, E);
             }
         }
         if (ph + 1 < args.ph_hi) { xcd_barrier(xbar); if (REPS(10) > 1) xcd_barrier(xbar); }
```

Measured after the change: 3.030 ms. -12.1%, faster.
